# Kernel optimization log

Measured on AMD Instinct MI355X. Metric: run time of the kernel, lower is better.

The kernel has to match this reference:

```python
"""Hybrid diffusion / flow-matching backbone: DEPTH layers of one trunk with two parallel head groups per layer.

Group A is a chunked spatial-gating token MLP (gMLP style); group B is a bidirectional chunked gated linear attention (GLA). Both read the same adaLN-modulated, RMS-normalised input, and their outputs are concatenated into one output projection. The channel mixer is a dense SwiGLU FFN. Sandwich RMSNorm (pre and post) surrounds every sub-layer, and an adaLN gate scales each residual update. Context tokens form an un-noised prefix that runs through the same weights, modulated by c_ctx.

Inputs:
  x      (BATCH, SEQ, D_MODEL)      latent tokens, raster order over a GRID_W-wide grid
  c      (BATCH, D_MODEL)           per-sample conditioning vector
  ctx    (BATCH, CTX_LEN, D_MODEL)  context token sequence
  c_ctx  (D_MODEL,)                 learned conditioning vector for context tokens
  per-layer weights stacked along a leading DEPTH axis
Output: (BATCH, SEQ, D_MODEL) latent stream.
"""
import jax, jax.numpy as jnp
from jax import lax

D_MODEL = 2048
BATCH = 4
SEQ = 4096
DEPTH = 4

GRID_W = 64
CTX_LEN = 256
CHUNK = 128
ROWS_PER_CHUNK = CHUNK // GRID_W
MIX_W = D_MODEL
A_WIDTH = MIX_W // 2
A_HEADS = 8
A_HEAD_DIM = A_WIDTH // A_HEADS
B_WIDTH = MIX_W - A_WIDTH
B_HEADS = 4
B_DV = B_WIDTH // B_HEADS
B_DK = B_DV // 2
B_KEY_W = B_HEADS * B_DK
GATE_RANK = 16
GATE_TAU = 16.0
FFN_HIDDEN = -(-8 * D_MODEL // (3 * 256)) * 256
P_IN = 2 * A_WIDTH + 2 * B_KEY_W + 2 * B_WIDTH + 2 * GATE_RANK
EPS = 1e-6


def rms_norm(x, g):
    xf = x.astype(jnp.float32)
    y = xf * lax.rsqrt(jnp.mean(xf * xf, axis=-1, keepdims=True) + EPS)
    return (y * g.astype(jnp.float32)).astype(x.dtype)


def layer_norm(x, g, b):
    xf = x.astype(jnp.float32)
    mu = jnp.mean(xf, axis=-1, keepdims=True)
    var = jnp.mean(jnp.square(xf - mu), axis=-1, keepdims=True)
    y = (xf - mu) * lax.rsqrt(var + EPS)
    return (y * g.astype(jnp.float32) + b.astype(jnp.float32)).astype(x.dtype)


def modulate(h, shift, scale):
    return h * (1 + scale) + shift


def split_proj(p):
    sizes = (A_WIDTH, A_WIDTH, B_KEY_W, B_KEY_W, B_WIDTH, B_WIDTH, GATE_RANK, GATE_RANK)
    out, start = [], 0
    for s in sizes:
        out.append(p[..., start:start + s])
        start += s
    return out


def spatial_gating(u, v, ln_g, ln_b, w_s, b_s, n_chunks):
    bsz, length, _ = u.shape
    u = jax.nn.gelu(u).reshape(bsz, n_chunks, CHUNK, A_HEADS, A_HEAD_DIM)
    v = jax.nn.gelu(v).reshape(bsz, length, A_HEADS, A_HEAD_DIM)
    v = layer_norm(v, ln_g.reshape(A_HEADS, A_HEAD_DIM), ln_b.reshape(A_HEADS, A_HEAD_DIM))
    v = v.reshape(bsz, n_chunks, CHUNK, A_HEADS, A_HEAD_DIM)
    mixed = jnp.einsum('hij,bnjhd->bnihd', w_s, v) + b_s.T[None, None, :, :, None]
    return (u * mixed).reshape(bsz, length, A_WIDTH)


def gla_prep(q, k, v, d_f, d_b, wd2_f, bd_f, wd2_b, bd_b):
    bsz, length, _ = q.shape
    def heads(t, d):
        return t.astype(jnp.float32).reshape(bsz, length, B_HEADS, d)
    q = heads(q, B_DK) * (B_DK ** -0.5)
    k = heads(k, B_DK)
    v = heads(v, B_DV)
    la_f = heads(jax.nn.log_sigmoid((d_f @ wd2_f + bd_f).astype(jnp.float32)) / GATE_TAU, B_DK)
    la_b = heads(jax.nn.log_sigmoid((d_b @ wd2_b + bd_b).astype(jnp.float32)) / GATE_TAU, B_DK)
    return q, k, v, la_f, la_b


def gla_scan(q, k, v, log_a, s0):
    bsz, length, nh, _ = q.shape
    n = length // CHUNK
    def to_chunks(t):
        return t.reshape(bsz, n, CHUNK, nh, t.shape[-1]).transpose(1, 0, 3, 2, 4)
    tri = jnp.tril(jnp.ones((CHUNK, CHUNK), dtype=bool))[None, None, :, :, None]
    def step(s, inp):
        qc, kc, vc, gc = inp
        b = jnp.cumsum(gc, axis=2)
        b_last = b[:, :, -1:, :]
        rel = jnp.where(tri, b[:, :, :, None, :] - b[:, :, None, :, :], -jnp.inf)
        scores = jnp.einsum('bhid,bhjd,bhijd->bhij', qc, kc, jnp.exp(rel))
        o = jnp.einsum('bhij,bhje->bhie', scores, vc) + jnp.einsum('bhid,bhde->bhie', qc * jnp.exp(b), s)
        s = jnp.exp(b_last[:, :, 0, :, None]) * s + jnp.einsum('bhjd,bhje->bhde', kc * jnp.exp(b_last - b), vc)
        return s, o
    s_fin, o = lax.scan(step, s0, (to_chunks(q), to_chunks(k), to_chunks(v), to_chunks(log_a)))
    o = o.transpose(1, 0, 3, 2, 4).reshape(bsz, length, nh, -1)
    return o, s_fin


def bidir_gla(px, pc):
    qx, kx, vx, fx, bx = px
    qc, kc, vc, fc, bc = pc
    s0 = jnp.zeros((qx.shape[0], B_HEADS, B_DK, B_DV), jnp.float32)
    flip = lambda t: jnp.flip(t, axis=1)
    oc_f, sc_f = gla_scan(qc, kc, vc, fc, s0)
    ox_f, _ = gla_scan(qx, kx, vx, fx, sc_f)
    oc_b, sc_b = gla_scan(flip(qc), flip(kc), flip(vc), flip(bc), s0)
    ox_b, _ = gla_scan(flip(qx), flip(kx), flip(vx), flip(bx), sc_b)
    return ox_f + flip(ox_b), oc_f + flip(oc_b)


def gla_out(o, g, out_g):
    bsz, length = o.shape[:2]
    y = o * lax.rsqrt(jnp.mean(o * o, axis=-1, keepdims=True) + EPS) * out_g.astype(jnp.float32).reshape(B_HEADS, B_DV)
    return y.reshape(bsz, length, B_WIDTH).astype(g.dtype) * jax.nn.silu(g)


def swiglu(h, w_in, w_out):
    a, b = jnp.split(h @ w_in, 2, axis=-1)
    return (jax.nn.silu(a) * b) @ w_out


def trunk_layer(x, xc, c_act, cc_act, w_mod, b_mod, g_pre_mix, g_post_mix, g_pre_ffn, g_post_ffn, w_in, ln_g, ln_b, w_s, b_s, wd2_f, bd_f, wd2_b, bd_b, out_g, w_out, w_ffn_in, w_ffn_out, rows, update_ctx):
    mod_x = jnp.split((c_act @ w_mod + b_mod)[:, None, :], 6, axis=-1)
    mod_c = jnp.split(cc_act @ w_mod + b_mod, 6, axis=-1)
    hx = modulate(rms_norm(x, g_pre_mix), mod_x[0], mod_x[1])
    hc = modulate(rms_norm(xc, g_pre_mix), mod_c[0], mod_c[1])
    ux, vx, qx, kx, vvx, gx, dfx, dbx = split_proj(hx @ w_in)
    uc, vc, qc, kc, vvc, gc, dfc, dbc = split_proj(hc @ w_in)
    gla_x, gla_c = bidir_gla(gla_prep(qx, kx, vvx, dfx, dbx, wd2_f, bd_f, wd2_b, bd_b),
                             gla_prep(qc, kc, vvc, dfc, dbc, wd2_f, bd_f, wd2_b, bd_b))
    a_x = spatial_gating(ux, vx, ln_g, ln_b, w_s, b_s, rows // ROWS_PER_CHUNK)
    y_x = jnp.concatenate([a_x, gla_out(gla_x, gx, out_g)], axis=-1) @ w_out
    x = x + mod_x[2] * rms_norm(y_x, g_post_mix)
    f_x = swiglu(modulate(rms_norm(x, g_pre_ffn), mod_x[3], mod_x[4]), w_ffn_in, w_ffn_out)
    x = x + mod_x[5] * rms_norm(f_x, g_post_ffn)
    if update_ctx:
        a_c = spatial_gating(uc, vc, ln_g, ln_b, w_s, b_s, xc.shape[1] // CHUNK)
        y_c = jnp.concatenate([a_c, gla_out(gla_c, gc, out_g)], axis=-1) @ w_out
        xc = xc + mod_c[2] * rms_norm(y_c, g_post_mix)
        f_c = swiglu(modulate(rms_norm(xc, g_pre_ffn), mod_c[3], mod_c[4]), w_ffn_in, w_ffn_out)
        xc = xc + mod_c[5] * rms_norm(f_c, g_post_ffn)
    return x, xc


def setup_inputs(seed: int = 0) -> dict:
    key = jax.random.key(seed)
    ks = iter(jax.random.split(key, 32))
    f32 = jnp.float32
    def nrm(shape, scale=1.0):
        return jax.random.normal(next(ks), shape, f32) * scale
    def gain(shape):
        return 1.0 + nrm(shape, 0.05)
    L = DEPTH
    return {
        'x': nrm((BATCH, SEQ, D_MODEL)),
        'c': nrm((BATCH, D_MODEL)),
        'ctx': nrm((BATCH, CTX_LEN, D_MODEL)),
        'c_ctx': nrm((D_MODEL,)),
        'w_mod': nrm((L, D_MODEL, 6 * D_MODEL), 0.5 * D_MODEL ** -0.5),
        'b_mod': nrm((L, 6 * D_MODEL), 0.01),
        'g_pre_mix': gain((L, D_MODEL)),
        'g_post_mix': gain((L, D_MODEL)),
        'g_pre_ffn': gain((L, D_MODEL)),
        'g_post_ffn': gain((L, D_MODEL)),
        'w_in': nrm((L, D_MODEL, P_IN), D_MODEL ** -0.5),
        'gmlp_ln_g': gain((L, A_WIDTH)),
        'gmlp_ln_b': nrm((L, A_WIDTH), 0.01),
        'gmlp_ws': nrm((L, A_HEADS, CHUNK, CHUNK), CHUNK ** -0.5),
        'gmlp_bs': gain((L, A_HEADS, CHUNK)),
        'gla_wd2_fwd': nrm((L, GATE_RANK, B_KEY_W), GATE_RANK ** -0.5),
        'gla_bd_fwd': nrm((L, B_KEY_W), 0.1),
        'gla_wd2_bwd': nrm((L, GATE_RANK, B_KEY_W), GATE_RANK ** -0.5),
        'gla_bd_bwd': nrm((L, B_KEY_W), 0.1),
        'gla_out_g': gain((L, B_WIDTH)),
        'w_out': nrm((L, MIX_W, D_MODEL), MIX_W ** -0.5),
        'w_ffn_in': nrm((L, D_MODEL, 2 * FFN_HIDDEN), D_MODEL ** -0.5),
        'w_ffn_out': nrm((L, FFN_HIDDEN, D_MODEL), FFN_HIDDEN ** -0.5),
    }


def reference(x, c, ctx, c_ctx, w_mod, b_mod, g_pre_mix, g_post_mix, g_pre_ffn, g_post_ffn, w_in, gmlp_ln_g, gmlp_ln_b, gmlp_ws, gmlp_bs, gla_wd2_fwd, gla_bd_fwd, gla_wd2_bwd, gla_bd_bwd, gla_out_g, w_out, w_ffn_in, w_ffn_out):
    rows = x.shape[1] // GRID_W
    c_act = jax.nn.silu(c)
    cc_act = jax.nn.silu(c_ctx)
    xc = ctx
    for i in range(DEPTH):
        x, xc = trunk_layer(x, xc, c_act, cc_act, w_mod[i], b_mod[i], g_pre_mix[i], g_post_mix[i], g_pre_ffn[i], g_post_ffn[i], w_in[i], gmlp_ln_g[i], gmlp_ln_b[i], gmlp_ws[i], gmlp_bs[i], gla_wd2_fwd[i], gla_bd_fwd[i], gla_wd2_bwd[i], gla_bd_bwd[i], gla_out_g[i], w_out[i], w_ffn_in[i], w_ffn_out[i], rows, i < DEPTH - 1)
    return x
```

## Files before the change

### kernel.hip

```cpp
#include <hip/hip_runtime.h>
#include <cstdio>
#include <cstdint>
namespace pg8 {
#define PG8_LAS __attribute__((address_space(3)))
typedef unsigned short bf16_t;
typedef short bf16x8 __attribute__((ext_vector_type(8)));
typedef float f32x4 __attribute__((ext_vector_type(4)));
typedef unsigned u32x4 __attribute__((ext_vector_type(4)));
constexpr int BM = 256, BK = 64, HALF = 128, HTB = HALF * BK * 2  , STAGE_BYTES = 8 * HTB, NXCD = 8, WGM = 8;

__host__ __device__ __forceinline__ int lds_byte(int r, int c) { const int st = (r >> 4) * 2 + (c >> 5), rr = r & 15, cc = c & 31, ob = rr * 64 + cc * 2; return st * 1024 + (ob ^ (((ob >> 9) & 1) << 5)); }
__host__ __device__ __forceinline__ void stage_rc(int b, int& R, int& C) { const int st = b / 1024, sb = b % 1024, swz = sb ^ (((sb >> 9) & 1) << 5); R = (st >> 1) * 16 + swz / 64; C = (st & 1) * 32 + (swz % 64) / 2; }
__host__ __device__ __forceinline__ int perm32(int rho) { const int n = rho >> 4, i = rho & 15; return 8 * (i >> 2) + 4 * n + (i & 3); }

struct Unit { int pm, pn; };
struct Gemm { const bf16_t* A; const bf16_t* Bt; int M, N, K, pad; };

struct StaticOrder {
    int nM, nN, nwg, G, c;
    __host__ __device__ void init(int M, int N, int G_, int c_) { nM = M / BM; nN = N / BM; nwg = nM * nN; G = G_; c = c_; }
    __host__ __device__ bool next(int i, Unit& u) const {
        const long L = (long)i * G + c; if (L >= nwg) return false;
        int wgid = (int)L; { const int q = nwg / NXCD, r = nwg % NXCD, xcd = wgid % NXCD, off = wgid / NXCD; wgid = (xcd < r ? xcd * (q + 1) : r * (q + 1) + (xcd - r) * q) + off; }
        const int nig = WGM * nN, gid = wgid / nig, fm = gid * WGM, gsz = (nM - fm) < WGM ? (nM - fm) : WGM;
        u.pm = fm + ((wgid % nig) % gsz); u.pn = (wgid % nig) / gsz; return true;
    }
    __device__ __forceinline__ void a_ready(const Unit&) const {}
    __device__ __forceinline__ void done(const Unit&) const {}
};


__device__ __forceinline__ unsigned cvt_pk_bf16(float lo, float hi) { unsigned r; asm volatile("v_cvt_pk_bf16_f32 %0, %1, %2" : "=v"(r) : "v"(lo), "v"(hi)); return r; }
__device__ __forceinline__ float fast_sigmoid(float x) { return __builtin_amdgcn_rcpf(1.0f + __builtin_amdgcn_exp2f(-1.4426950408889634f * x)); }
__device__ __forceinline__ float gelu_tanh(float x) { const float y = 1.5957691216057308f * (x + 0.044715f * x * x * x); return x * fast_sigmoid(y); }
__device__ __forceinline__ float silu_f(float x) { return x * fast_sigmoid(x); }

struct EpiF32 {
    static constexpr bool PERM = false, AFTER_DRAIN = false;
    float* C; int ldc; int pad;
    __device__ __forceinline__ void operator()(const f32x4 (&acc)[2][2][4][2], const Unit& u, int wr, int wc, int fr, int fq) const {
        const int row0 = u.pm * BM + wr * 64 + fr, col0 = u.pn * BM + wc * 32 + 4 * fq;
#pragma unroll
        for (int ai = 0; ai < 2; ++ai)
#pragma unroll
            for (int m = 0; m < 4; ++m) { float* rowp = C + (size_t)(row0 + ai * HALF + m * 16) * ldc + col0;
#pragma unroll
                for (int bj = 0; bj < 2; ++bj)
#pragma unroll
                    for (int n = 0; n < 2; ++n) *(f32x4*)(rowp + bj * HALF + n * 16) = acc[ai][bj][m][n]; }
    }
};
struct EpiProj {
    static constexpr bool PERM = true, AFTER_DRAIN = false;
    bf16_t* O; int ldc; int ngelu;
    __device__ __forceinline__ void operator()(const f32x4 (&acc)[2][2][4][2], const Unit& u, int wr, int wc, int fr, int fq) const {
        const int row0 = u.pm * BM + wr * 64 + fr, col0 = u.pn * BM + wc * 32 + 8 * fq;
        const bool act = u.pn < ngelu;
#pragma unroll
        for (int ai = 0; ai < 2; ++ai)
#pragma unroll
            for (int m = 0; m < 4; ++m) { bf16_t* rowp = O + (size_t)(row0 + ai * HALF + m * 16) * ldc + col0;
#pragma unroll
                for (int bj = 0; bj < 2; ++bj) { f32x4 v0 = acc[ai][bj][m][0], v1 = acc[ai][bj][m][1];
                    if (act) {
#pragma unroll
                        for (int j = 0; j < 4; ++j) { v0[j] = gelu_tanh(v0[j]); v1[j] = gelu_tanh(v1[j]); } }
                    u32x4 w; w.x = cvt_pk_bf16(v0[0], v0[1]); w.y = cvt_pk_bf16(v0[2], v0[3]); w.z = cvt_pk_bf16(v1[0], v1[1]); w.w = cvt_pk_bf16(v1[2], v1[3]);
                    *(u32x4*)(rowp + bj * HALF) = w; } }
    }
};
struct EpiSwiglu {
    static constexpr bool PERM = true, AFTER_DRAIN = false;
    bf16_t* O; int ldc; int pad;
    __device__ __forceinline__ void operator()(const f32x4 (&acc)[2][2][4][2], const Unit& u, int wr, int wc, int fr, int fq) const {
        const int row0 = u.pm * BM + wr * 64 + fr, col0 = u.pn * HALF + wc * 32 + 8 * fq;
#pragma unroll
        for (int ai = 0; ai < 2; ++ai)
#pragma unroll
            for (int m = 0; m < 4; ++m) { bf16_t* rowp = O + (size_t)(row0 + ai * HALF + m * 16) * ldc + col0;
                f32x4 h0, h1;
#pragma unroll
                for (int j = 0; j < 4; ++j) { h0[j] = silu_f(acc[ai][0][m][0][j]) * acc[ai][1][m][0][j]; h1[j] = silu_f(acc[ai][0][m][1][j]) * acc[ai][1][m][1][j]; }
                u32x4 w; w.x = cvt_pk_bf16(h0[0], h0[1]); w.y = cvt_pk_bf16(h0[2], h0[3]); w.z = cvt_pk_bf16(h1[0], h1[1]); w.w = cvt_pk_bf16(h1[2], h1[3]);
                *(u32x4*)rowp = w; }
    }
};

template <class Epi, class Sched, bool ALIGN_EPI = false, bool SP2 = false>
__device__ __forceinline__ void gemm_phase(PG8_LAS unsigned char* lds, const Gemm g, const Sched& S, const Epi& E) {
    int tid_o = threadIdx.x; asm volatile("" : "+v"(tid_o));
    const int tid = tid_o, wid = __builtin_amdgcn_readfirstlane(tid >> 6), lane = tid & 63, wr = wid >> 2, wc = wid & 3, fr = lane & 15, fq = lane >> 4;
    const int K = g.K, nt = K / BK;
    unsigned voffA[2], voffB[2];
#pragma unroll
    for (int i = 0; i < 2; ++i) { int R, C; stage_rc(tid * 16 + i * 8192, R, C); const int Rb = Epi::PERM ? ((R & ~31) + perm32(R & 31)) : R;
        voffA[i] = (unsigned)(R * K + C) * 2u; voffB[i] = (unsigned)(Rb * K + C) * 2u; }
    const size_t kstep = (size_t)(BK * 2);
    const size_t hstep = (size_t)HALF * K * 2;
    const size_t tstep = 2 * hstep;
    const unsigned ldsw = (unsigned)wid * 1024u;
    const int aoff = lds_byte(wr * 64 + fr, fq * 8), boff = lds_byte(wc * 32 + fr, fq * 8);
#define PG8_SA(b, h) (((b) * 2 + (h)) * HTB)
#define PG8_SB(b, h) ((4 + (b) * 2 + (h)) * HTB)
#define PG8_STAGE(bufoff, gbase, voff) do { _Pragma("unroll") for (int _i = 0; _i < 2; ++_i) \
        __builtin_amdgcn_global_load_lds((const unsigned*)((const char*)(gbase) + (voff)[_i]), (PG8_LAS unsigned*)(lds + (bufoff) + ldsw + _i * 8192), 16, 0, 0); } while (0)
#define PG8_LDA(dst, b, h) do { _Pragma("unroll") for (int m = 0; m < 4; ++m) _Pragma("unroll") for (int k = 0; k < 2; ++k) dst[m][k] = *(const PG8_LAS bf16x8*)(lds + PG8_SA(b, h) + aoff + m * 2048 + k * 1024); } while (0)
#define PG8_LDB(dst, b, h) do { _Pragma("unroll") for (int n = 0; n < 2; ++n) _Pragma("unroll") for (int k = 0; k < 2; ++k) dst[n][k] = *(const PG8_LAS bf16x8*)(lds + PG8_SB(b, h) + boff + n * 2048 + k * 1024); } while (0)
#define PG8_MMA(ai, bj, At, Bt) do { __builtin_amdgcn_s_setprio(1); _Pragma("unroll") for (int m = 0; m < 4; ++m) _Pragma("unroll") for (int n = 0; n < 2; ++n) _Pragma("unroll") for (int k = 0; k < 2; ++k) \
        acc[ai][bj][m][n] = __builtin_amdgcn_mfma_f32_16x16x32_bf16(Bt[n][k], At[m][k], acc[ai][bj][m][n], 0, 0, 0); __builtin_amdgcn_s_setprio(0); } while (0)
#define PG8_WAIT_V(n) asm volatile("s_waitcnt vmcnt(" #n ")" ::: "memory")
#define PG8_WAIT_L(n) asm volatile("s_waitcnt lgkmcnt(" #n ")" ::: "memory")
#define PG8_BAR __builtin_amdgcn_s_barrier()
#define PG8_SCHED __builtin_amdgcn_sched_barrier(0)
    Unit cur, nxt; int ui = 0;
    if (!S.next(0, cur)) return;
    f32x4 acc[2][2][4][2];
#pragma unroll
    for (int a = 0; a < 2; ++a)
#pragma unroll
        for (int b = 0; b < 2; ++b)
#pragma unroll
            for (int m = 0; m < 4; ++m)
#pragma unroll
                for (int n = 0; n < 2; ++n) acc[a][b][m][n] = (f32x4){0.f, 0.f, 0.f, 0.f};
    bf16x8 At[4][2], B0[2][2], B1[2][2];
    const char* cA = (const char*)g.A + (size_t)cur.pm * tstep; const char* cB = (const char*)g.Bt + (size_t)cur.pn * tstep;
    S.a_ready(cur);
    if constexpr (SP2) {
        PG8_STAGE(PG8_SB(0, 0), cB, voffB); PG8_STAGE(PG8_SB(0, 1), cB + hstep, voffB); PG8_STAGE(PG8_SA(0, 0), cA, voffA); PG8_STAGE(PG8_SA(0, 1), cA + hstep, voffA);
        if (wr == 1) PG8_BAR;
        PG8_WAIT_V(2); PG8_BAR;
        PG8_STAGE(PG8_SB(1, 0), cB + kstep, voffB); PG8_STAGE(PG8_SA(1, 0), cA + kstep, voffA); PG8_STAGE(PG8_SB(1, 1), cB + hstep + kstep, voffB);
        PG8_WAIT_V(6); PG8_BAR;
    } else {
        PG8_STAGE(PG8_SB(0, 0), cB, voffB); PG8_STAGE(PG8_SA(0, 0), cA, voffA); PG8_STAGE(PG8_SB(0, 1), cB + hstep, voffB); PG8_STAGE(PG8_SA(0, 1), cA + hstep, voffA);
        if (wr == 1) PG8_BAR;
        PG8_WAIT_V(4); PG8_BAR;
        PG8_STAGE(PG8_SB(1, 0), cB + kstep, voffB); PG8_STAGE(PG8_SA(1, 0), cA + kstep, voffA); PG8_STAGE(PG8_SB(1, 1), cB + hstep + kstep, voffB);
        PG8_WAIT_V(6); PG8_BAR;
    }
    for (;;) {
        const bool has_next = S.next(ui + 1, nxt);
        const char* nA = has_next ? (const char*)g.A + (size_t)nxt.pm * tstep : cA; const char* nB = has_next ? (const char*)g.Bt + (size_t)nxt.pn * tstep : cB;
        for (int t = 0; t < nt; t += 2) {
            const bool last = (t == nt - 2);
            const char* a1 = cA + (size_t)(t + 1) * kstep;
            const char* a2 = last ? nA : cA + (size_t)(t + 2) * kstep; const char* b2 = last ? nB : cB + (size_t)(t + 2) * kstep;
            const char* a3 = a2 + kstep; const char* b3 = b2 + kstep;
            if (last && has_next) S.a_ready(nxt);
            if constexpr (SP2) {
            PG8_LDB(B0, 0, 0); PG8_LDB(B1, 0, 1); PG8_SCHED; PG8_LDA(At, 0, 0); PG8_STAGE(PG8_SA(1, 1), a1 + hstep, voffA);
            PG8_WAIT_V(8); PG8_WAIT_L(0); PG8_BAR; PG8_MMA(0, 0, At, B0); PG8_MMA(0, 1, At, B1); PG8_BAR; PG8_SCHED;
            PG8_LDA(At, 0, 1); PG8_STAGE(PG8_SB(0, 0), b2, voffB); PG8_STAGE(PG8_SB(0, 1), b2 + hstep, voffB); PG8_STAGE(PG8_SA(0, 0), a2, voffA);
            PG8_WAIT_V(8); PG8_WAIT_L(0); PG8_BAR; PG8_MMA(1, 0, At, B0); PG8_MMA(1, 1, At, B1); PG8_BAR; PG8_SCHED;
            PG8_LDB(B0, 1, 0); PG8_LDB(B1, 1, 1); PG8_SCHED; PG8_LDA(At, 1, 0); PG8_STAGE(PG8_SA(0, 1), a2 + hstep, voffA);
            PG8_WAIT_V(8); PG8_WAIT_L(0); PG8_BAR; PG8_MMA(0, 0, At, B0); PG8_MMA(0, 1, At, B1); PG8_BAR; PG8_SCHED;
            PG8_LDA(At, 1, 1); PG8_STAGE(PG8_SB(1, 0), b3, voffB); PG8_STAGE(PG8_SB(1, 1), b3 + hstep, voffB); PG8_STAGE(PG8_SA(1, 0), a3, voffA);
            PG8_WAIT_V(8); PG8_WAIT_L(0); PG8_BAR; PG8_MMA(1, 0, At, B0); PG8_MMA(1, 1, At, B1); PG8_BAR; PG8_SCHED;
            } else {
            PG8_LDB(B0, 0, 0); PG8_SCHED; PG8_LDA(At, 0, 0); PG8_STAGE(PG8_SA(1, 1), a1 + hstep, voffA);
            PG8_WAIT_L(8); PG8_BAR; PG8_WAIT_L(0); PG8_MMA(0, 0, At, B0); PG8_BAR; PG8_SCHED;
            PG8_LDB(B1, 0, 1); PG8_STAGE(PG8_SB(0, 0), b2, voffB);
            PG8_BAR; PG8_WAIT_L(0); PG8_MMA(0, 1, At, B1); PG8_BAR;
            PG8_LDA(At, 0, 1); PG8_STAGE(PG8_SA(0, 0), a2, voffA);
            PG8_BAR; PG8_WAIT_L(0); PG8_MMA(1, 0, At, B0); PG8_BAR; PG8_SCHED;
            PG8_STAGE(PG8_SB(0, 1), b2 + hstep, voffB);
            PG8_WAIT_V(6); PG8_BAR; PG8_MMA(1, 1, At, B1); PG8_BAR;
            PG8_LDB(B0, 1, 0); PG8_SCHED; PG8_LDA(At, 1, 0); PG8_STAGE(PG8_SA(0, 1), a2 + hstep, voffA);
            PG8_WAIT_L(8); PG8_BAR; PG8_WAIT_L(0); PG8_MMA(0, 0, At, B0); PG8_BAR; PG8_SCHED;
            PG8_LDB(B1, 1, 1); PG8_STAGE(PG8_SB(1, 0), b3, voffB);
            PG8_BAR; PG8_WAIT_L(0); PG8_MMA(0, 1, At, B1); PG8_BAR;
            PG8_LDA(At, 1, 1); PG8_STAGE(PG8_SA(1, 0), a3, voffA);
            PG8_BAR; PG8_WAIT_L(0); PG8_MMA(1, 0, At, B0); PG8_BAR; PG8_SCHED;
            PG8_STAGE(PG8_SB(1, 1), b3 + hstep, voffB);
            PG8_WAIT_V(6); PG8_BAR; PG8_MMA(1, 1, At, B1); PG8_BAR;
            }
        }
        if constexpr (ALIGN_EPI) { if (wr == 0) PG8_BAR; }
        if constexpr (!Epi::AFTER_DRAIN) { E(acc, cur, wr, wc, fr, fq); S.done(cur); }
        if (!has_next) break;
#pragma unroll
        for (int a = 0; a < 2; ++a)
#pragma unroll
            for (int b = 0; b < 2; ++b)
#pragma unroll
                for (int m = 0; m < 4; ++m)
#pragma unroll
                    for (int n = 0; n < 2; ++n) acc[a][b][m][n] = (f32x4){0.f, 0.f, 0.f, 0.f};
        cur = nxt; cA = nA; cB = nB; ++ui;
        if constexpr (ALIGN_EPI) { if (wr == 1) PG8_BAR; }
    }
    PG8_WAIT_V(0);
    if constexpr (!ALIGN_EPI) { if (wr == 0) PG8_BAR; }
    PG8_BAR;
    if constexpr (Epi::AFTER_DRAIN) { E.fused(acc, cur, wr, wc, fr, fq, lds, wid, lane); S.done(cur); }
#undef PG8_SA
#undef PG8_SB
#undef PG8_STAGE
#undef PG8_LDA
#undef PG8_LDB
#undef PG8_MMA
#undef PG8_WAIT_V
#undef PG8_WAIT_L
#undef PG8_BAR
#undef PG8_SCHED
}
}
#define XB_TMO      128
#define XB_XCNT(j)  (256  + 64 * (j))
#define XB_XSUB(j)  (1280 + 64 * (j))
#define XB_XGEN(j)  (2304 + 64 * (j))
#define XB_TOP      3328
#define XB_TOPGEN   3392
#define XCD_BAR_WORDS 3456
#define XB_SPIN_CAP (1u << 18)
#define LAS __attribute__((address_space(3)))

__device__ __forceinline__ unsigned xb_ld(unsigned* p)              { return __hip_atomic_load(p, __ATOMIC_RELAXED, __HIP_MEMORY_SCOPE_AGENT); }
__device__ __forceinline__ unsigned xb_add(unsigned* p, unsigned v) { return __hip_atomic_fetch_add(p, v, __ATOMIC_RELAXED, __HIP_MEMORY_SCOPE_AGENT); }
__device__ __forceinline__ unsigned xb_xcc_id() { return (unsigned)__builtin_amdgcn_s_getreg((3 << 11) | 20) & 0xFu; }
#define XB_SPIN(cond, bar) do { unsigned _sp = 0; while (cond) { __builtin_amdgcn_s_sleep(1); \
    if ((++_sp & 255u) == 0u) { if (xb_ld(&(bar)[XB_TMO])) break; if (_sp > XB_SPIN_CAP) { atomicAdd(&(bar)[XB_TMO], 1u); break; } } } } while (0)

struct XcdBarrier {
    unsigned* bar; unsigned x;
    volatile LAS unsigned* st;
};

__device__ __forceinline__ XcdBarrier xcd_barrier_post(unsigned* bar, volatile LAS unsigned* st) {
    XcdBarrier b; b.bar = bar; b.x = xb_xcc_id(); b.st = st;
    if (threadIdx.x == 0) (void)xb_add(&bar[XB_XCNT(b.x)], 1u);
    return b;
}
__device__ __forceinline__ void xcd_barrier_complete(unsigned* bar, unsigned x, unsigned& nloc, unsigned& nx) {
    const unsigned G = gridDim.x * gridDim.y * gridDim.z;
    unsigned sum, cnt, mine, sp = 0u;
    for (;;) {
        sum = 0u; cnt = 0u; mine = 0u;
#pragma unroll
        for (unsigned j = 0; j < 16; ++j) { const unsigned c = xb_ld(&bar[XB_XCNT(j)]); sum += c; cnt += (c > 0u) ? 1u : 0u; mine = (j == x) ? c : mine; }
        if (sum == G) break;
        __builtin_amdgcn_s_sleep(1);
        if ((++sp & 255u) == 0u) { if (xb_ld(&bar[XB_TMO])) break; if (sp > XB_SPIN_CAP) { atomicAdd(&bar[XB_TMO], 1u); break; } }
    }
    nloc = mine > 0u ? mine : 1u; nx = cnt > 0u ? cnt : 1u;
}

__device__ __forceinline__ void xcd_barrier(const XcdBarrier& b) {
    asm volatile("s_waitcnt vmcnt(0)" ::: "memory");
    __syncthreads();
    if (threadIdx.x == 0) {
        unsigned* bar = b.bar;
        __builtin_amdgcn_s_waitcnt(0);
        unsigned nloc = b.st[0], nx = b.st[1];
        if (nloc == 0u) { xcd_barrier_complete(bar, b.x, nloc, nx); b.st[0] = nloc; b.st[1] = nx; }
        const unsigned old = xb_add(&bar[XB_XSUB(b.x)], 1u);
        const unsigned gen = old / nloc;
        if (old + 1u == (gen + 1u) * nloc) {
            __builtin_amdgcn_fence(__ATOMIC_RELEASE, "agent");
            asm volatile("s_waitcnt vmcnt(0)" ::: "memory");
            const unsigned og = xb_add(&bar[XB_TOP], 1u);
            const unsigned tg = og / nx;
            if (og + 1u == (tg + 1u) * nx) xb_add(&bar[XB_TOPGEN], 1u);
            else XB_SPIN(xb_ld(&bar[XB_TOPGEN]) == tg, bar);
            __builtin_amdgcn_fence(__ATOMIC_ACQUIRE, "agent");
            xb_add(&bar[XB_XGEN(b.x)], 1u);
            asm volatile("s_waitcnt vmcnt(0)" ::: "memory");
        } else {
            XB_SPIN(xb_ld(&bar[XB_XGEN(b.x)]) == gen, bar);
            __builtin_amdgcn_fence(__ATOMIC_ACQUIRE, "agent");
            asm volatile("s_waitcnt vmcnt(0)" ::: "memory");
        }
    }
    __syncthreads();
}

typedef unsigned short bf16;
typedef float f32x4 __attribute__((ext_vector_type(4)));
typedef unsigned u32x4 __attribute__((ext_vector_type(4)));
typedef unsigned u32x2 __attribute__((ext_vector_type(2)));
constexpr int D = 2048, NB = 4, SEQ = 4096, NL = 4, CTX = 256, CH = 128;
constexpr int MX = NB * SEQ, MC = NB * CTX, M = MX + MC;
constexpr int PIN = 5152, NP = 5376, FF = 5632, NMOD = 6 * D;
constexpr int C_U = 0, C_V = 1024, C_Q = 2048, C_K = 2560, C_VV = 3072, C_G = 4096, C_DF = 5120, C_DB = 5136;
constexpr int NCHUNK = M / CH;
constexpr float EPS = 1e-6f;
constexpr size_t MiB = 1u << 20;
constexpr size_t WS_CTL = 0, WS_MOD = 1 * MiB, ZERO_BYTES = 2 * MiB, WS_WIN = 2 * MiB, WS_WOUT = WS_WIN + 84 * MiB, WS_WFI = WS_WOUT + 32 * MiB, WS_WFO = WS_WFI + 176 * MiB,
                 WS_X = WS_WFO + 88 * MiB, WS_H = WS_X + 136 * MiB, WS_P = WS_H + 68 * MiB, WS_CAT = WS_P + 179 * MiB, WS_Y = WS_CAT + 68 * MiB, WS_HID = WS_Y + 136 * MiB,
                 WS_DS = WS_HID + 187 * MiB, WS_SP = WS_DS + 136 * MiB, WS_DEC = WS_SP + 68 * MiB, WS_WSB = WS_DEC + 1 * MiB, WS_QK = WS_WSB + 1 * MiB, WS_END = WS_QK + 68 * MiB;
static_assert((size_t)NL * NP * D * 2 <= 84 * MiB && (size_t)NL * 2 * FF * D * 2 <= 176 * MiB && (size_t)NL * D * FF * 2 <= 88 * MiB && (size_t)M * NP * 2 <= 179 * MiB && (size_t)M * FF * 2 <= 187 * MiB, "ws map");
constexpr int CW_BAR = 4096;
constexpr int LDS_BYTES = 163840, MISC_OFF = LDS_BYTES - 256;

__device__ __forceinline__ float bf2f(bf16 b) { return __uint_as_float(((unsigned)b) << 16); }
__device__ __forceinline__ unsigned f2bf(float f) { unsigned u = __float_as_uint(f); return (u + 0x7fffu + ((u >> 16) & 1u)) >> 16; }
__device__ __forceinline__ unsigned pk2(float lo, float hi) { return f2bf(lo) | (f2bf(hi) << 16); }
__device__ __forceinline__ float wave_sum(float v) {
#pragma unroll
    for (int o = 1; o < 64; o <<= 1) v += __shfl_xor(v, o);
    return v;
}
__device__ __forceinline__ float sigmoid_acc(float x) { return 1.0f / (1.0f + __expf(-x)); }
__device__ __forceinline__ float silu_acc(float x) { return x * sigmoid_acc(x); }
__device__ __forceinline__ float log_sigmoid(float z) { return fminf(z, 0.f) - log1pf(__expf(-fabsf(z))); }
__device__ __forceinline__ int mod_row(int row) { return row < MX ? row / SEQ : NB; }
#define LDS_WAIT() asm volatile("s_waitcnt lgkmcnt(0)" ::: "memory")


__device__ __forceinline__ int map_col(int mode, int r) {
    if (mode == 0) return r;
    if (mode == 1) return r < PIN ? r : -1;
    const int pn = r >> 8, rr = r & 255; return rr < 128 ? pn * 128 + rr : FF + pn * 128 + (rr - 128);
}
__device__ __forceinline__ void transpose_item(const float* W, int K, int Nsrc, bf16* T, int n0, int c0, int k0, LAS float* scr, int lane) {
    if (c0 >= 0) {
#pragma unroll 8
        for (int i = 0; i < 32; ++i) { const int kk = 2 * i + (lane >> 5); scr[kk * 33 + (lane & 31)] = W[(size_t)(k0 + kk) * Nsrc + c0 + (lane & 31)]; }
    } else {
#pragma unroll 8
        for (int i = 0; i < 32; ++i) { const int kk = 2 * i + (lane >> 5); scr[kk * 33 + (lane & 31)] = 0.f; }
    }
    LDS_WAIT(); asm volatile("" ::: "memory");
    const int c = lane & 7;
#pragma unroll
    for (int j = 0; j < 4; ++j) { const int n = (lane >> 3) + 8 * j; const LAS float* s = scr + (8 * c) * 33 + n;
        u32x4 o; o.x = pk2(s[0 * 33], s[1 * 33]); o.y = pk2(s[2 * 33], s[3 * 33]); o.z = pk2(s[4 * 33], s[5 * 33]); o.w = pk2(s[6 * 33], s[7 * 33]);
        *(u32x4*)(T + (size_t)(n0 + n) * K + k0 + 8 * c) = o; }
    LDS_WAIT(); asm volatile("" ::: "memory");
}
__device__ __forceinline__ void conv_matrix(const float* W, bf16* T, int K, int Nsrc, int Ndst, int mode, int& it0, int gw, int ngw, LAS float* scr, int lane) {
    const int nblk = Ndst / 32, per_layer = (K / 64) * nblk, total = NL * per_layer;
    int first = ((gw - it0) % ngw + ngw) % ngw;
    for (int it = first; it < total; it += ngw) {
        const int l = it / per_layer, r = it % per_layer, kb = r / nblk, nb = r % nblk;
        transpose_item(W + (size_t)l * K * Nsrc, K, Nsrc, T + (size_t)l * Ndst * K, 32 * nb, map_col(mode, 32 * nb), 64 * kb, scr, lane);
    }
    it0 += total;
}
struct RowArgs { const float* xin_x; const float* xin_c; const bf16* Y; float* X; float* out; bf16* H; const float* modA; const float* modB; const float* gA; const float* gB; int mode; int write_h; int to_out; int pad; };
__device__ __forceinline__ void row_pass(const RowArgs& a, int row, int lane) {
    const int mr = mod_row(row);
    const float* xsrc = (a.mode == 2 || a.xin_x == nullptr) ? a.X + (size_t)row * D : (row < MX ? a.xin_x + (size_t)row * D : a.xin_c + (size_t)(row - MX) * D);
    f32x4 x[8];
#pragma unroll
    for (int j = 0; j < 8; ++j) x[j] = *(const f32x4*)(xsrc + 4 * lane + 256 * j);
    if (a.mode != 0) {
        const bf16* yr = a.Y + (size_t)row * D; const float* mg = a.modA + (size_t)mr * NMOD + (a.mode == 1 ? 2 : 5) * D;
        f32x4 y[8]; float ss = 0.f;
#pragma unroll
        for (int j = 0; j < 8; ++j) { const u32x2 yw = *(const u32x2*)(yr + 4 * lane + 256 * j); y[j] = (f32x4){__uint_as_float(yw.x << 16), __uint_as_float(yw.x & 0xffff0000u), __uint_as_float(yw.y << 16), __uint_as_float(yw.y & 0xffff0000u)}; ss += (y[j][0] * y[j][0] + y[j][1] * y[j][1]) + (y[j][2] * y[j][2] + y[j][3] * y[j][3]); }
        const float rstd = rsqrtf(wave_sum(ss) * (1.f / D) + EPS);
#pragma unroll
        for (int j = 0; j < 8; ++j) { const f32x4 g = *(const f32x4*)(a.gA + 4 * lane + 256 * j), mm = *(const f32x4*)(mg + 4 * lane + 256 * j); x[j] = x[j] + mm * (y[j] * rstd * g); }
        float* dst = (a.to_out && row < MX) ? a.out + (size_t)row * D : a.X + (size_t)row * D;
        if (!(a.to_out && row >= MX)) {
#pragma unroll
            for (int j = 0; j < 8; ++j) *(f32x4*)(dst + 4 * lane + 256 * j) = x[j]; }
    }
    if (a.write_h) {
        float ss = 0.f;
#pragma unroll
        for (int j = 0; j < 8; ++j) ss += (x[j][0] * x[j][0] + x[j][1] * x[j][1]) + (x[j][2] * x[j][2] + x[j][3] * x[j][3]);
        const float rstd = rsqrtf(wave_sum(ss) * (1.f / D) + EPS);
        const float* msh = (a.mode == 1 ? a.modA + (size_t)mr * NMOD + 3 * D : a.modB + (size_t)mr * NMOD);
        const float* msc = msh + D;
        bf16* hr = a.H + (size_t)row * D;
#pragma unroll
        for (int j = 0; j < 8; ++j) { const f32x4 g = *(const f32x4*)(a.gB + 4 * lane + 256 * j), sh = *(const f32x4*)(msh + 4 * lane + 256 * j), sc = *(const f32x4*)(msc + 4 * lane + 256 * j);
            const f32x4 h = (x[j] * rstd * g) * (sc + 1.0f) + sh; u32x2 w; w.x = pk2(h[0], h[1]); w.y = pk2(h[2], h[3]); *(u32x2*)(hr + 4 * lane + 256 * j) = w; }
    }
}

__device__ __forceinline__ void gmlp_unit_simple(const bf16* P, bf16* CAT, const float* ln_g, const float* ln_b, const float* ws, const float* bs, int cid, int h, LAS float* vln, int tid) {
    { const int j = tid >> 2, qd = tid & 3; const bf16* vp = P + (size_t)(cid * CH + j) * NP + C_V + h * 128 + qd * 32;
      float v[32]; float s = 0.f;
#pragma unroll
      for (int i = 0; i < 4; ++i) { const u32x4 w = *(const u32x4*)(vp + 8 * i);
#pragma unroll
          for (int e = 0; e < 4; ++e) { v[8 * i + 2 * e] = __uint_as_float(w[e] << 16); v[8 * i + 2 * e + 1] = __uint_as_float(w[e] & 0xffff0000u); } }
#pragma unroll
      for (int i = 0; i < 32; ++i) s += v[i];
      s += __shfl_xor(s, 1); s += __shfl_xor(s, 2); const float mu = s * (1.f / 128.f); float q = 0.f;
#pragma unroll
      for (int i = 0; i < 32; ++i) { v[i] -= mu; q += v[i] * v[i]; }
      q += __shfl_xor(q, 1); q += __shfl_xor(q, 2); const float rstd = rsqrtf(q * (1.f / 128.f) + EPS);
#pragma unroll
      for (int i = 0; i < 32; ++i) { const int d = qd * 32 + i; vln[j * CH + d] = v[i] * rstd * ln_g[h * 128 + d] + ln_b[h * 128 + d]; } }
    __syncthreads();
    const int d = tid & 127, ig = __builtin_amdgcn_readfirstlane(tid >> 7);
    for (int ii = 0; ii < 32; ++ii) { const int i = ig * 32 + ii; const float* wr = ws + ((size_t)h * CH + i) * CH; float acc = 0.f;
#pragma unroll 16
        for (int j = 0; j < CH; ++j) acc += wr[j] * vln[j * CH + d];
        const size_t row = (size_t)cid * CH + i; const float u = bf2f(P[row * NP + C_U + h * 128 + d]);
        CAT[row * D + h * 128 + d] = (bf16)f2bf(u * (acc + bs[h * CH + i])); }
    __syncthreads();
}


typedef short bf16x8 __attribute__((ext_vector_type(8)));
typedef short s16x4 __attribute__((ext_vector_type(4)));
typedef short v4i16_t __attribute__((ext_vector_type(4)));
constexpr int PQ = 288, PV = 544;
constexpr int L_QT = 0, L_KT = 36864, L_ST = 0, L_V = 73728, L_DF = 143360, L_TOT = 151552;
__device__ __forceinline__ s16x4 tr_read(const LAS unsigned char* p) { return __builtin_bit_cast(s16x4, __builtin_amdgcn_ds_read_tr16_b64_v4i16((LAS v4i16_t*)p)); }
__device__ __forceinline__ bf16x8 cat8(s16x4 lo, s16x4 hi) { return (bf16x8){lo[0], lo[1], lo[2], lo[3], hi[0], hi[1], hi[2], hi[3]}; }
__device__ __forceinline__ float logsig_fast(float z) { return fminf(z, 0.f) - __logf(1.0f + __expf(-fabsf(z))); }
__device__ __forceinline__ f32x4 mfma16(bf16x8 a, bf16x8 b, f32x4 c) { return __builtin_amdgcn_mfma_f32_16x16x32_bf16(a, b, c, 0, 0, 0); }

__device__ __forceinline__ void v_tile_issue(const bf16* P, int cid, int h, u32x4 (&vr)[8], int tid) {
#pragma unroll
    for (int i = 0; i < 8; ++i) { const int idx = tid + 512 * i, row = idx >> 5, ch = idx & 31; vr[i] = *(const u32x4*)(P + (size_t)(cid * CH + row) * NP + C_VV + h * 256 + ch * 8); }
}
__device__ __forceinline__ void v_tile_park(const u32x4 (&vr)[8], LAS unsigned char* V, int tid) {
#pragma unroll
    for (int i = 0; i < 8; ++i) { const int idx = tid + 512 * i, row = idx >> 5, ch = idx & 31; *(LAS u32x4*)(V + row * PV + ch * 16) = vr[i]; }
}
__device__ __forceinline__ void gla_prep(const bf16* P, const float* wd2, const float* bd, float* dec_out, int cid, int h, int dir, LAS unsigned char* lds, int tid) {
    LAS float* DF = (LAS float*)(lds + L_DF); LAS float* TOT = (LAS float*)(lds + L_TOT);
    LAS bf16* QT = (LAS bf16*)(lds + L_QT); LAS bf16* KT = (LAS bf16*)(lds + L_KT);
    asm volatile("" : "+v"(tid));
    const int d = tid & 127, seg = tid >> 7;
    u32x4 rk[4], rq[4];
#pragma unroll
    for (int i = 0; i < 4; ++i) { const int idx = tid + 512 * i, row = idx >> 4, ch = idx & 15; const bf16* pr = P + (size_t)(cid * CH + row) * NP + h * 128 + ch * 8;
        rk[i] = *(const u32x4*)(pr + C_K); rq[i] = *(const u32x4*)(pr + C_Q); }
    { const int j = tid >> 2, r0 = (tid & 3) * 4; const u32x2 w = *(const u32x2*)(P + (size_t)(cid * CH + j) * NP + (dir ? C_DB : C_DF) + r0);
      const f32x4 f = {__uint_as_float(w.x << 16), __uint_as_float(w.x & 0xffff0000u), __uint_as_float(w.y << 16), __uint_as_float(w.y & 0xffff0000u)}; *(LAS f32x4*)(DF + j * 16 + r0) = f; }
    float wd[16];
#pragma unroll
    for (int r = 0; r < 16; ++r) wd[r] = wd2[r * 512 + h * 128 + d];
    const float bdv = bd[h * 128 + d];
    __syncthreads();
    float bl[32]; float run = 0.f;
#pragma unroll
    for (int jj = 0; jj < 32; ++jj) { const int pos = 32 * seg + jj, j = dir ? 127 - pos : pos; const LAS f32x4* dfp = (const LAS f32x4*)(DF + j * 16);
        const f32x4 a = dfp[0], b = dfp[1], c = dfp[2], e = dfp[3];
        float z = bdv;
        z += a[0] * wd[0]; z += a[1] * wd[1]; z += a[2] * wd[2]; z += a[3] * wd[3]; z += b[0] * wd[4]; z += b[1] * wd[5]; z += b[2] * wd[6]; z += b[3] * wd[7];
        z += c[0] * wd[8]; z += c[1] * wd[9]; z += c[2] * wd[10]; z += c[3] * wd[11]; z += e[0] * wd[12]; z += e[1] * wd[13]; z += e[2] * wd[14]; z += e[3] * wd[15];
        run += logsig_fast(z) * (1.f / 16.f); bl[jj] = run; }
    TOT[seg * 128 + d] = run;
#pragma unroll
    for (int i = 0; i < 4; ++i) { const int idx = tid + 512 * i, row = idx >> 4, ch = idx & 15;
        *(LAS u32x4*)((LAS unsigned char*)KT + row * PQ + ch * 16) = rk[i]; *(LAS u32x4*)((LAS unsigned char*)QT + row * PQ + ch * 16) = rq[i]; }
    __syncthreads();
    float off = 0.f, tot = 0.f;
#pragma unroll
    for (int s = 0; s < 4; ++s) { const float t = TOT[s * 128 + d]; tot += t; off += (s < seg) ? t : 0.f; }
    if (seg == 0) { const float dc = __expf(tot); dec_out[d] = dc; DF[d] = dc; }
#pragma unroll
    for (int jj = 0; jj < 32; ++jj) { const int pos = 32 * seg + jj, j = dir ? 127 - pos : pos; const float b = bl[jj] + off;
        const float k = bf2f(KT[j * (PQ / 2) + d]), q = bf2f(QT[j * (PQ / 2) + d]), eb = __expf(b);
        QT[j * (PQ / 2) + d] = (bf16)f2bf(q * 0.08838834764831845f * eb); KT[j * (PQ / 2) + d] = (bf16)f2bf(k * __builtin_amdgcn_rcpf(eb)); }
}
__device__ __forceinline__ void gla_g1_unit(const bf16* P, const float* wd2, const float* bd, bf16* DS, float* DEC, bf16* QKG, int cid, int h, int dir, LAS unsigned char* lds, int tid, int lane, int wave) {
    const int unit = (cid * 4 + h) * 2 + dir;
    asm volatile("" : "+v"(tid));
    u32x4 vr[8]; v_tile_issue(P, cid, h, vr, tid);
    gla_prep(P, wd2, bd, DEC + (size_t)unit * 128, cid, h, dir, lds, tid);
    v_tile_park(vr, lds + L_V, tid);
    __syncthreads();
    int t2 = tid; asm volatile("" : "+v"(t2)); (void)lane;
    const int wdb = wave >> 1, we = wave & 1, g = (t2 >> 4) & 3, li = t2 & 15, q = li >> 2, p = li & 3;
    const LAS unsigned char* QT = lds + L_QT; const LAS unsigned char* KT = lds + L_KT; const LAS unsigned char* V = lds + L_V;
    { bf16* dst = QKG + (size_t)unit * 32768;
#pragma unroll
      for (int i = 0; i < 4; ++i) { const int idx = t2 + 512 * i, row = idx >> 4, ch = idx & 15;
          *(u32x4*)(dst + row * 128 + ch * 8) = *(const LAS u32x4*)(QT + row * PQ + ch * 16); *(u32x4*)(dst + 16384 + row * 128 + ch * 8) = *(const LAS u32x4*)(KT + row * PQ + ch * 16); } }
    f32x4 acc[2][8];
#pragma unroll
    for (int dt = 0; dt < 2; ++dt)
#pragma unroll
        for (int et = 0; et < 8; ++et) acc[dt][et] = (f32x4){0.f, 0.f, 0.f, 0.f};
#pragma unroll
    for (int ks = 0; ks < 4; ++ks) { const int row = 32 * ks + 8 * g + q;
        bf16x8 X[2], Y[8];
#pragma unroll
        for (int dt = 0; dt < 2; ++dt) X[dt] = cat8(tr_read(KT + row * PQ + (32 * wdb + 16 * dt + 4 * p) * 2), tr_read(KT + (row + 4) * PQ + (32 * wdb + 16 * dt + 4 * p) * 2));
#pragma unroll
        for (int et = 0; et < 8; ++et) Y[et] = cat8(tr_read(V + row * PV + (128 * we + 16 * et + 4 * p) * 2), tr_read(V + (row + 4) * PV + (128 * we + 16 * et + 4 * p) * 2));
#pragma unroll
        for (int et = 0; et < 8; ++et) { acc[0][et] = mfma16(X[0], Y[et], acc[0][et]); acc[1][et] = mfma16(X[1], Y[et], acc[1][et]); } }
    const LAS float* DECL = (const LAS float*)(lds + L_DF);
#pragma unroll
    for (int dt = 0; dt < 2; ++dt) { const int d0 = 32 * wdb + 16 * dt + 4 * g; const f32x4 dc = *(const LAS f32x4*)(DECL + d0);
#pragma unroll
        for (int et = 0; et < 8; ++et) { const int e = 128 * we + 16 * et + li; const f32x4 v = acc[dt][et] * dc; u32x2 w; w.x = pg8::cvt_pk_bf16(v[0], v[1]); w.y = pg8::cvt_pk_bf16(v[2], v[3]); *(u32x2*)(DS + ((size_t)unit * 256 + e) * 128 + d0) = w; } }
    __syncthreads();
}
__device__ __forceinline__ int gla_chain_cid(int s, int b, int dir) { return dir ? (s < 2 ? 128 + 2 * b + (1 - s) : 32 * b + 31 - (s - 2)) : (s < 2 ? 128 + 2 * b + s : 32 * b + (s - 2)); }
__device__ __forceinline__ void gla_g2_item(const bf16* DS, const float* DEC, bf16* SP, int item) {
    const int chain = item >> 13, ed = item & 8191, b = chain >> 3, h = (chain >> 1) & 3, dir = chain & 1, e = ed >> 5, d0 = (ed & 31) * 4;
    f32x4 S = {0.f, 0.f, 0.f, 0.f};
#pragma unroll 2
    for (int s = 0; s < 34; ++s) { const int cid = gla_chain_cid(s, b, dir), unit = (cid * 4 + h) * 2 + dir; const size_t off = ((size_t)unit * 256 + e) * 128 + d0;
        const f32x4 dec = *(const f32x4*)(DEC + (size_t)unit * 128 + d0); const u32x2 dw = *(const u32x2*)(DS + off);
        const f32x4 ds = {__uint_as_float(dw.x << 16), __uint_as_float(dw.x & 0xffff0000u), __uint_as_float(dw.y << 16), __uint_as_float(dw.y & 0xffff0000u)};
        u32x2 w; w.x = pk2(S[0], S[1]); w.y = pk2(S[2], S[3]); *(u32x2*)(SP + off) = w;
        S = dec * S + ds; }
}
__device__ __forceinline__ void qk_issue(const bf16* QKG, int unit, u32x4 (&r)[8], int tid) {
#pragma unroll
    for (int i = 0; i < 8; ++i) r[i] = *(const u32x4*)(QKG + (size_t)unit * 32768 + (size_t)(tid + 512 * i) * 8);
}
__device__ __forceinline__ void qk_park(const u32x4 (&r)[8], LAS unsigned char* lds, int tid) {
#pragma unroll
    for (int i = 0; i < 8; ++i) { const int idx = tid + 512 * i; *(LAS u32x4*)(lds + L_QT + (idx >> 4) * PQ + (idx & 15) * 16) = r[i]; }
}
__device__ __forceinline__ void gla_g3_unit(const bf16* P, const bf16* QKG, const bf16* SP, const float* out_g, bf16* CAT, int cid, int h, LAS unsigned char* lds, int tid, int lane, int wave) {
    asm volatile("" : "+v"(tid));
    const int w = wave; (void)lane;
    const LAS unsigned char* QT = lds + L_QT; const LAS unsigned char* KT = lds + L_KT; LAS unsigned char* ST = lds + L_ST; const LAS unsigned char* V = lds + L_V;
    static_assert(L_KT == L_QT + 128 * PQ, "q~ and k~ tiles are adjacent");
    { u32x4 vr[8], qk[8]; v_tile_issue(P, cid, h, vr, tid); qk_issue(QKG, (cid * 4 + h) * 2, qk, tid); v_tile_park(vr, lds + L_V, tid); qk_park(qk, lds, tid); }
    __syncthreads();
    f32x4 o[16];
#pragma unroll
    for (int et = 0; et < 16; ++et) o[et] = (f32x4){0.f, 0.f, 0.f, 0.f};
    u32x4 qk1[8];
#pragma unroll
    for (int dir = 0; dir < 2; ++dir) {
        const int unit = (cid * 4 + h) * 2 + dir;
        int t2 = tid; asm volatile("" : "+v"(t2));
        const int g = (t2 >> 4) & 3, li = t2 & 15, q = li >> 2, p = li & 3;
        u32x4 sp[8];
#pragma unroll
        for (int i = 0; i < 8; ++i) sp[i] = *(const u32x4*)(SP + (size_t)unit * 32768 + (size_t)(tid + 512 * i) * 8);
        bf16x8 Yq[4];
#pragma unroll
        for (int ks = 0; ks < 4; ++ks) Yq[ks] = *(const LAS bf16x8*)(QT + (16 * w + li) * PQ + (32 * ks + 8 * g) * 2);
        bf16x8 Pf[4];
#pragma unroll
        for (int kp = 0; kp < 4; ++kp) {
            f32x4 s0 = {0.f, 0.f, 0.f, 0.f}, s1 = {0.f, 0.f, 0.f, 0.f};
            const int t0 = 2 * kp, t1 = 2 * kp + 1;
            const bool a0 = dir ? (t0 >= w) : (t0 <= w), a1 = dir ? (t1 >= w) : (t1 <= w);
            if (a0 && a1) {
                bf16x8 K0[4], K1[4];
#pragma unroll
                for (int ks = 0; ks < 4; ++ks) { K0[ks] = *(const LAS bf16x8*)(KT + (16 * t0 + li) * PQ + (32 * ks + 8 * g) * 2); K1[ks] = *(const LAS bf16x8*)(KT + (16 * t1 + li) * PQ + (32 * ks + 8 * g) * 2); }
#pragma unroll
                for (int ks = 0; ks < 4; ++ks) { s0 = mfma16(K0[ks], Yq[ks], s0); s1 = mfma16(K1[ks], Yq[ks], s1); }
            } else if (a0) {
                bf16x8 K0[4];
#pragma unroll
                for (int ks = 0; ks < 4; ++ks) K0[ks] = *(const LAS bf16x8*)(KT + (16 * t0 + li) * PQ + (32 * ks + 8 * g) * 2);
#pragma unroll
                for (int ks = 0; ks < 4; ++ks) s0 = mfma16(K0[ks], Yq[ks], s0);
            } else if (a1) {
                bf16x8 K1[4];
#pragma unroll
                for (int ks = 0; ks < 4; ++ks) K1[ks] = *(const LAS bf16x8*)(KT + (16 * t1 + li) * PQ + (32 * ks + 8 * g) * 2);
#pragma unroll
                for (int ks = 0; ks < 4; ++ks) s1 = mfma16(K1[ks], Yq[ks], s1);
            }
            if (t0 == w) {
#pragma unroll
                for (int r = 0; r < 4; ++r) { const bool keep = dir ? (4 * g + r >= li) : (4 * g + r <= li); s0[r] = keep ? s0[r] : 0.f; } }
            if (t1 == w) {
#pragma unroll
                for (int r = 0; r < 4; ++r) { const bool keep = dir ? (4 * g + r >= li) : (4 * g + r <= li); s1[r] = keep ? s1[r] : 0.f; } }
            u32x4 pw; pw.x = pg8::cvt_pk_bf16(s0[0], s0[1]); pw.y = pg8::cvt_pk_bf16(s0[2], s0[3]); pw.z = pg8::cvt_pk_bf16(s1[0], s1[1]); pw.w = pg8::cvt_pk_bf16(s1[2], s1[3]);
            Pf[kp] = __builtin_bit_cast(bf16x8, pw);
        }
#pragma unroll
        for (int kp = 0; kp < 4; ++kp) {
            const bool act = dir ? (2 * kp + 1 >= w) : (2 * kp <= w);
            if (act) {
#pragma unroll
                for (int hf = 0; hf < 2; ++hf) {
                    bf16x8 Xv[8];
#pragma unroll
                    for (int i = 0; i < 8; ++i) { const int et = 8 * hf + i; Xv[i] = cat8(tr_read(V + (32 * kp + 4 * g + q) * PV + (16 * et + 4 * p) * 2), tr_read(V + (32 * kp + 16 + 4 * g + q) * PV + (16 * et + 4 * p) * 2)); }
#pragma unroll
                    for (int i = 0; i < 8; ++i) o[8 * hf + i] = mfma16(Xv[i], Pf[kp], o[8 * hf + i]);
                }
            }
        }
        __syncthreads();
#pragma unroll
        for (int i = 0; i < 8; ++i) { const int idx = tid + 512 * i; *(LAS u32x4*)(ST + (idx >> 4) * PQ + (idx & 15) * 16) = sp[i]; }
        if (dir == 0) qk_issue(QKG, unit + 1, qk1, tid);
        __syncthreads();
#pragma unroll
        for (int ks = 0; ks < 4; ++ks)
#pragma unroll
            for (int hf = 0; hf < 2; ++hf) {
                bf16x8 Xs[8];
#pragma unroll
                for (int i = 0; i < 8; ++i) Xs[i] = *(const LAS bf16x8*)(ST + (16 * (8 * hf + i) + li) * PQ + (32 * ks + 8 * g) * 2);
#pragma unroll
                for (int i = 0; i < 8; ++i) o[8 * hf + i] = mfma16(Xs[i], Yq[ks], o[8 * hf + i]);
            }
        __syncthreads();
        if (dir == 0) { qk_park(qk1, lds, tid); __syncthreads(); }
    }
    int t3 = tid; asm volatile("" : "+v"(t3));
    const int g = (t3 >> 4) & 3, li = t3 & 15;
    float ss = 0.f;
#pragma unroll
    for (int et = 0; et < 16; ++et) ss += (o[et][0] * o[et][0] + o[et][1] * o[et][1]) + (o[et][2] * o[et][2] + o[et][3] * o[et][3]);
    ss += __shfl_xor(ss, 16); ss += __shfl_xor(ss, 32);
    const float rstd = rsqrtf(ss * (1.f / 256.f) + EPS);
    const size_t row = (size_t)cid * CH + 16 * w + li;
#pragma unroll
    for (int et = 0; et < 16; ++et) { const int e0 = h * 256 + 16 * et + 4 * g; const f32x4 gg = *(const f32x4*)(out_g + e0); const u32x2 gw = *(const u32x2*)(P + row * NP + C_G + e0);
        const float g0 = __uint_as_float(gw.x << 16), g1 = __uint_as_float(gw.x & 0xffff0000u), g2 = __uint_as_float(gw.y << 16), g3 = __uint_as_float(gw.y & 0xffff0000u);
        u32x2 ow; ow.x = pk2(o[et][0] * rstd * gg[0] * silu_acc(g0), o[et][1] * rstd * gg[1] * silu_acc(g1)); ow.y = pk2(o[et][2] * rstd * gg[2] * silu_acc(g2), o[et][3] * rstd * gg[3] * silu_acc(g3));
        *(u32x2*)(CAT + row * D + 1024 + e0) = ow; }
}

__device__ __forceinline__ void gmlp_unit_fast(const bf16* P, bf16* CAT, const float* ln_g, const float* ln_b, const bf16* WSB, const float* bs, int cid, int h, LAS unsigned char* lds, int tid, int wave) {
    asm volatile("" : "+v"(tid));
    LAS unsigned char* VL = lds;
    const int g = (tid >> 4) & 3, li = tid & 15, q = li >> 2, p = li & 3, w = wave;
    const size_t row = (size_t)cid * CH + 16 * w + li;
    bf16x8 Yw[4]; u32x2 uw[8];
#pragma unroll
    for (int ks = 0; ks < 4; ++ks) Yw[ks] = *(const bf16x8*)(WSB + ((size_t)(h * CH + 16 * w + li)) * CH + 32 * ks + 8 * g);
#pragma unroll
    for (int dt = 0; dt < 8; ++dt) uw[dt] = *(const u32x2*)(P + row * NP + C_U + h * 128 + 16 * dt + 4 * g);
    const float bsv = bs[h * CH + 16 * w + li];
    { const int j = tid >> 2, qd = tid & 3; const bf16* vp = P + (size_t)(cid * CH + j) * NP + C_V + h * 128 + qd * 32;
      float v[32]; float s = 0.f;
#pragma unroll
      for (int i = 0; i < 4; ++i) { const u32x4 w = *(const u32x4*)(vp + 8 * i);
#pragma unroll
          for (int e = 0; e < 4; ++e) { v[8 * i + 2 * e] = __uint_as_float(w[e] << 16); v[8 * i + 2 * e + 1] = __uint_as_float(w[e] & 0xffff0000u); } }
#pragma unroll
      for (int i = 0; i < 32; ++i) s += v[i];
      s += __shfl_xor(s, 1); s += __shfl_xor(s, 2); const float mu = s * (1.f / 128.f); float q = 0.f;
#pragma unroll
      for (int i = 0; i < 32; ++i) { v[i] -= mu; q += v[i] * v[i]; }
      q += __shfl_xor(q, 1); q += __shfl_xor(q, 2); const float rstd = rsqrtf(q * (1.f / 128.f) + EPS);
      const float* gp = ln_g + h * 128 + qd * 32; const float* bp = ln_b + h * 128 + qd * 32;
#pragma unroll
      for (int i = 0; i < 4; ++i) { const f32x4 g0 = *(const f32x4*)(gp + 8 * i), g1 = *(const f32x4*)(gp + 8 * i + 4), b0 = *(const f32x4*)(bp + 8 * i), b1 = *(const f32x4*)(bp + 8 * i + 4);
          u32x4 o; o.x = pk2(v[8 * i + 0] * rstd * g0[0] + b0[0], v[8 * i + 1] * rstd * g0[1] + b0[1]); o.y = pk2(v[8 * i + 2] * rstd * g0[2] + b0[2], v[8 * i + 3] * rstd * g0[3] + b0[3]);
          o.z = pk2(v[8 * i + 4] * rstd * g1[0] + b1[0], v[8 * i + 5] * rstd * g1[1] + b1[1]); o.w = pk2(v[8 * i + 6] * rstd * g1[2] + b1[2], v[8 * i + 7] * rstd * g1[3] + b1[3]);
          *(LAS u32x4*)(VL + j * PQ + (qd * 32 + 8 * i) * 2) = o; } }
    __syncthreads();
    f32x4 acc[8];
#pragma unroll
    for (int dt = 0; dt < 8; ++dt) acc[dt] = (f32x4){0.f, 0.f, 0.f, 0.f};
#pragma unroll
    for (int ks = 0; ks < 4; ++ks) {
        bf16x8 X[8];
#pragma unroll
        for (int dt = 0; dt < 8; ++dt) X[dt] = cat8(tr_read(VL + (32 * ks + 8 * g + q) * PQ + (16 * dt + 4 * p) * 2), tr_read(VL + (32 * ks + 8 * g + q + 4) * PQ + (16 * dt + 4 * p) * 2));
#pragma unroll
        for (int dt = 0; dt < 8; ++dt) acc[dt] = mfma16(X[dt], Yw[ks], acc[dt]);
    }
#pragma unroll
    for (int dt = 0; dt < 8; ++dt) { const int c0 = h * 128 + 16 * dt + 4 * g;
        const float u0 = __uint_as_float(uw[dt].x << 16), u1 = __uint_as_float(uw[dt].x & 0xffff0000u), u2 = __uint_as_float(uw[dt].y << 16), u3 = __uint_as_float(uw[dt].y & 0xffff0000u);
        u32x2 ow; ow.x = pk2(u0 * (acc[dt][0] + bsv), u1 * (acc[dt][1] + bsv)); ow.y = pk2(u2 * (acc[dt][2] + bsv), u3 * (acc[dt][3] + bsv));
        *(u32x2*)(CAT + row * D + c0) = ow; }
    __syncthreads();
}

constexpr int NPH = 2 + 9 * NL;
struct Args { const float* in[23]; float* out; unsigned char* ws; int ph_lo, ph_hi, li, pad; };

#ifndef DUP_MASK
#define DUP_MASK 0
#endif
#define REP(bit) for (int rep_ = 0; rep_ < (((DUP_MASK) >> (bit)) & 1) + 1; ++rep_)
#define IN(k) (lo <= (k) && (k) < hi)
#define PHASE_IDS() int tid = tid0; asm volatile("" : "+v"(tid)); const int lane = tid & 63, wave = __builtin_amdgcn_readfirstlane(tid >> 6), gw = bid * 8 + wave, ngw = G * 8; (void)lane; (void)gw; (void)ngw
#define SEAM(k) do { if (IN(k) && IN((k) + 1)) xcd_barrier(bar); } while (0)
template <int l> __device__ __forceinline__ void run_layer(const Args& a, LAS unsigned char* lds, const XcdBarrier& bar, int tid0, int G, int bid, int lo, int hi) {
    unsigned char* ws = a.ws;
    const float* x = a.in[0]; const float* ctx = a.in[2];
    const float* g_pre_mix = a.in[6]; const float* g_post_mix = a.in[7]; const float* g_pre_ffn = a.in[8]; const float* g_post_ffn = a.in[9];
    const float* ln_g = a.in[11]; const float* ln_b = a.in[12]; const float* gws = a.in[13]; const float* gbs = a.in[14];
    const float* wd2f = a.in[15]; const float* bdf = a.in[16]; const float* wd2b = a.in[17]; const float* bdb = a.in[18];
    const float* out_g = a.in[19];
    float* MOD = (float*)(ws + WS_MOD); bf16* WIN = (bf16*)(ws + WS_WIN); bf16* WOUT = (bf16*)(ws + WS_WOUT); bf16* WFI = (bf16*)(ws + WS_WFI); bf16* WFO = (bf16*)(ws + WS_WFO);
    float* X = (float*)(ws + WS_X); bf16* H = (bf16*)(ws + WS_H); bf16* P = (bf16*)(ws + WS_P); bf16* CAT = (bf16*)(ws + WS_CAT); bf16* Y = (bf16*)(ws + WS_Y); bf16* HID = (bf16*)(ws + WS_HID);
    bf16* DS = (bf16*)(ws + WS_DS); bf16* SP = (bf16*)(ws + WS_SP); float* DEC = (float*)(ws + WS_DEC); bf16* WSB = (bf16*)(ws + WS_WSB); bf16* QKG = (bf16*)(ws + WS_QK);
        const int pb = 2 + 9 * l;
        const float* modl = MOD + (size_t)l * 5 * NMOD;
        if (IN(pb + 0)) REP(1) { pg8::Gemm g{H, WIN + (size_t)l * NP * D, M, NP, D}; pg8::StaticOrder S; S.init(M, NP, G, bid); pg8::EpiProj E{P, NP, 8};
            pg8::gemm_phase<pg8::EpiProj, pg8::StaticOrder, true, true>(lds, g, S, E); }
        SEAM(pb + 0);
        if (IN(pb + 1)) REP(2) { PHASE_IDS();
            for (int u = bid; u < NCHUNK * 8; u += G)
                gmlp_unit_fast(P, CAT, ln_g + l * 1024, ln_b + l * 1024, WSB + (size_t)l * 8 * CH * CH, gbs + l * 8 * CH, u >> 3, u & 7, lds, tid, wave);
            for (int u = bid; u < NCHUNK * 8; u += G) { const int dir = u & 1, h = (u >> 1) & 3, cid = u >> 3;
                gla_g1_unit(P, (dir ? wd2b : wd2f) + l * 16 * 512, (dir ? bdb : bdf) + l * 512, DS, DEC, QKG, cid, h, dir, lds, tid, lane, wave); }
        }
        SEAM(pb + 1);
        if (IN(pb + 2)) REP(3) { PHASE_IDS();
            for (int it = bid * 512 + tid; it < 32 * 8192; it += G * 512) gla_g2_item(DS, DEC, SP, it);
        }
        SEAM(pb + 2);
        if (IN(pb + 3)) REP(4) { PHASE_IDS();
            for (int u = bid; u < NCHUNK * 4; u += G)
                gla_g3_unit(P, QKG, SP, out_g + l * 1024, CAT, u >> 2, u & 3, lds, tid, lane, wave);
        }
        SEAM(pb + 3);
        if (IN(pb + 4)) REP(5) { pg8::Gemm g{CAT, WOUT + (size_t)l * D * D, M, D, D}; pg8::StaticOrder S; S.init(M, D, G, bid); pg8::EpiProj E{Y, D, 0};
            pg8::gemm_phase<pg8::EpiProj, pg8::StaticOrder, true, true>(lds, g, S, E); }
        SEAM(pb + 4);
        if (IN(pb + 5)) { PHASE_IDS();
            RowArgs r{}; r.xin_x = l == 0 ? x : nullptr; r.xin_c = l == 0 ? ctx : nullptr; r.Y = Y; r.X = X; r.H = H; r.modA = modl; r.gA = g_post_mix + l * D; r.gB = g_pre_ffn + l * D; r.mode = 1; r.write_h = 1;
            for (int row = gw; row < M; row += ngw) row_pass(r, row, lane);
        }
        SEAM(pb + 5);
        if (IN(pb + 6)) REP(6) { pg8::Gemm g{H, WFI + (size_t)l * 2 * FF * D, M, 2 * FF, D}; pg8::StaticOrder S; S.init(M, 2 * FF, G, bid); pg8::EpiSwiglu E{HID, FF};
            pg8::gemm_phase<pg8::EpiSwiglu, pg8::StaticOrder, true, true>(lds, g, S, E); }
        SEAM(pb + 6);
        if (IN(pb + 7)) REP(7) { pg8::Gemm g{HID, WFO + (size_t)l * D * FF, M, D, FF}; pg8::StaticOrder S; S.init(M, D, G, bid); pg8::EpiProj E{Y, D, 0};
            pg8::gemm_phase<pg8::EpiProj, pg8::StaticOrder, true, true>(lds, g, S, E); }
        SEAM(pb + 7);
        if (IN(pb + 8)) { PHASE_IDS();
            RowArgs r{}; r.Y = Y; r.X = X; r.out = a.out; r.H = H; r.modA = modl; r.modB = modl + 5 * NMOD; r.gA = g_post_ffn + l * D; r.gB = g_pre_mix + (l + 1 < NL ? l + 1 : l) * D; r.mode = 2; r.write_h = (l + 1 < NL); r.to_out = (l + 1 == NL);
            for (int row = gw; row < M; row += ngw) row_pass(r, row, lane);
        }
        SEAM(pb + 8);
}
__global__ void __launch_bounds__(512, 2) mega(Args a) {
    extern __shared__ __attribute__((aligned(16))) unsigned char lds_raw[];
    LAS unsigned char* lds = (LAS unsigned char*)lds_raw;
    const int tid0 = threadIdx.x;
    const int G = gridDim.x, bid = blockIdx.x;
    volatile LAS unsigned* MISC = (volatile LAS unsigned*)(lds + MISC_OFF);
    if (tid0 < 32) MISC[tid0] = 0u;
    __syncthreads();
    unsigned char* ws = a.ws;
    const int lo = a.ph_lo, hi = a.ph_hi;
    XcdBarrier bar; bar.bar = (unsigned*)(ws + WS_CTL) + CW_BAR + a.li * XCD_BAR_WORDS; bar.x = 0; bar.st = nullptr;
    if (hi - lo > 1) bar = xcd_barrier_post((unsigned*)(ws + WS_CTL) + CW_BAR + a.li * XCD_BAR_WORDS, MISC + 8);
    const float* x = a.in[0]; const float* c = a.in[1]; const float* ctx = a.in[2]; const float* cctx = a.in[3];
    const float* w_mod = a.in[4]; const float* b_mod = a.in[5];
    const float* g_pre_mix = a.in[6]; const float* g_post_mix = a.in[7]; const float* g_pre_ffn = a.in[8]; const float* g_post_ffn = a.in[9];
    const float* w_in = a.in[10]; const float* ln_g = a.in[11]; const float* ln_b = a.in[12]; const float* gws = a.in[13]; const float* gbs = a.in[14];
    const float* wd2f = a.in[15]; const float* bdf = a.in[16]; const float* wd2b = a.in[17]; const float* bdb = a.in[18];
    const float* out_g = a.in[19]; const float* w_out = a.in[20]; const float* w_fi = a.in[21]; const float* w_fo = a.in[22];
    float* MOD = (float*)(ws + WS_MOD); bf16* WIN = (bf16*)(ws + WS_WIN); bf16* WOUT = (bf16*)(ws + WS_WOUT); bf16* WFI = (bf16*)(ws + WS_WFI); bf16* WFO = (bf16*)(ws + WS_WFO);
    float* X = (float*)(ws + WS_X); bf16* H = (bf16*)(ws + WS_H); bf16* P = (bf16*)(ws + WS_P); bf16* CAT = (bf16*)(ws + WS_CAT); bf16* Y = (bf16*)(ws + WS_Y); bf16* HID = (bf16*)(ws + WS_HID);
    bf16* DS = (bf16*)(ws + WS_DS); bf16* SP = (bf16*)(ws + WS_SP); float* DEC = (float*)(ws + WS_DEC); bf16* WSB = (bf16*)(ws + WS_WSB); bf16* QKG = (bf16*)(ws + WS_QK);

    if (IN(0)) REP(0) { PHASE_IDS();
        LAS float* act = (LAS float*)(lds + 8 * 8448);
        for (int i = tid; i < 5 * D; i += 512) { const int r = i / D, k = i % D; const float v = r < NB ? c[r * D + k] : cctx[k]; act[i] = silu_acc(v); }
        __syncthreads();
        for (int item = wave * G + bid; item < NL * (NMOD / 32); item += ngw) {
            const int cg = item % (NMOD / 32), l = item / (NMOD / 32), kq = lane >> 3;
            const int j = cg * 32 + 4 * (lane & 7);
            const float* w = w_mod + ((size_t)l * D + kq) * NMOD + j;
            f32x4 a0 = {0.f, 0.f, 0.f, 0.f}, a1 = a0, a2 = a0, a3 = a0, a4 = a0;
#pragma unroll 8
            for (int i = 0; i < D / 8; ++i) { const f32x4 xv = *(const f32x4*)(w + (size_t)(8 * i) * NMOD); const int k = 8 * i + kq;
                a0 += xv * act[0 * D + k]; a1 += xv * act[1 * D + k]; a2 += xv * act[2 * D + k]; a3 += xv * act[3 * D + k]; a4 += xv * act[4 * D + k]; }
#pragma unroll
            for (int t = 0; t < 4; ++t) {
#pragma unroll
                for (int o = 8; o < 64; o <<= 1) { a0[t] += __shfl_xor(a0[t], o); a1[t] += __shfl_xor(a1[t], o); a2[t] += __shfl_xor(a2[t], o); a3[t] += __shfl_xor(a3[t], o); a4[t] += __shfl_xor(a4[t], o); } }
            if (kq == 0) { const f32x4 bb = *(const f32x4*)(b_mod + (size_t)l * NMOD + j); float* o = MOD + (size_t)l * 5 * NMOD + j;
                *(f32x4*)(o) = a0 + bb; *(f32x4*)(o + NMOD) = a1 + bb; *(f32x4*)(o + 2 * NMOD) = a2 + bb; *(f32x4*)(o + 3 * NMOD) = a3 + bb; *(f32x4*)(o + 4 * NMOD) = a4 + bb; }
        }
        for (int it = bid * 512 + tid; it < NL * 8 * CH * CH / 8; it += G * 512) { const f32x4 a0 = *(const f32x4*)(gws + (size_t)it * 8), a1 = *(const f32x4*)(gws + (size_t)it * 8 + 4);
            u32x4 o; o.x = pk2(a0[0], a0[1]); o.y = pk2(a0[2], a0[3]); o.z = pk2(a1[0], a1[1]); o.w = pk2(a1[2], a1[3]); *(u32x4*)(WSB + (size_t)it * 8) = o; }
        LAS float* scr = (LAS float*)(lds + wave * 8448);
        int it0 = 0;
        conv_matrix(w_in, WIN, D, PIN, NP, 1, it0, gw, ngw, scr, lane);
        conv_matrix(w_out, WOUT, D, D, D, 0, it0, gw, ngw, scr, lane);
        conv_matrix(w_fi, WFI, D, 2 * FF, 2 * FF, 2, it0, gw, ngw, scr, lane);
        conv_matrix(w_fo, WFO, FF, D, D, 0, it0, gw, ngw, scr, lane);
    }
    SEAM(0);
    if (IN(1)) { PHASE_IDS();
        RowArgs r{}; r.xin_x = x; r.xin_c = ctx; r.X = X; r.H = H; r.modB = MOD; r.gB = g_pre_mix; r.mode = 0; r.write_h = 1;
        for (int row = gw; row < M; row += ngw) row_pass(r, row, lane);
    }
    SEAM(1);
    run_layer<0>(a, lds, bar, tid0, G, bid, lo, hi);
    run_layer<1>(a, lds, bar, tid0, G, bid, lo, hi);
    run_layer<2>(a, lds, bar, tid0, G, bid, lo, hi);
    run_layer<3>(a, lds, bar, tid0, G, bid, lo, hi);
#undef IN
#undef SEAM
}

#ifndef MK_SPLIT
#define MK_SPLIT 0
#endif
extern "C" void kernel_launch(void* const* d_in, const int* in_sizes, int n_in, void* d_out, int out_size, void* d_ws, size_t ws_size, hipStream_t stream) {
    static int grid = 0;
    if (grid == 0) {
        if (n_in != 23 || ws_size < WS_END || out_size != MX * D) { fprintf(stderr, "kernel_launch: unexpected shapes (n_in %d, ws %zu, out %d)\n", n_in, ws_size, out_size); grid = -1; return; }
        int dev = 0, cus = 0, per_cu = 0;
        if (hipGetDevice(&dev) != hipSuccess || hipDeviceGetAttribute(&cus, hipDeviceAttributeMultiprocessorCount, dev) != hipSuccess) { grid = -1; return; }
        if (hipFuncSetAttribute((const void*)mega, hipFuncAttributeMaxDynamicSharedMemorySize, LDS_BYTES) != hipSuccess) { fprintf(stderr, "kernel_launch: hipFuncSetAttribute failed\n"); grid = -1; return; }
        if (hipOccupancyMaxActiveBlocksPerMultiprocessor(&per_cu, (const void*)mega, 512, LDS_BYTES) != hipSuccess || per_cu < 1) { fprintf(stderr, "kernel_launch: occupancy query says %d\n", per_cu); }
        (void)hipGetLastError();
        grid = cus;
    }
    if (grid < 0) return;
    (void)hipMemsetAsync((char*)d_ws + WS_CTL, 0, ZERO_BYTES, stream);
    Args a{};
    for (int i = 0; i < 23; ++i) a.in[i] = (const float*)d_in[i];
    a.out = (float*)d_out; a.ws = (unsigned char*)d_ws;
#if MK_SPLIT
    for (int p = 0; p < NPH; ++p) { a.ph_lo = p; a.ph_hi = p + 1; a.li = 0; hipLaunchKernelGGL(mega, dim3(grid), dim3(512), LDS_BYTES, stream, a); }
#else
    a.ph_lo = 0; a.ph_hi = NPH; a.li = 0;
    hipLaunchKernelGGL(mega, dim3(grid), dim3(512), LDS_BYTES, stream, a);
#endif
}
```

Baseline: 8.143 ms.

## Skip dead context work in last layer, split-K context GEMMs, precompute row vectors

The last layer now processes only latent rows: no context chunks in the gMLP/GLA output stages, and the FFN and row passes run with MX rows, because the context stream is discarded after the final layer. In the other layers the context-token slices of the output-projection and FFN-down GEMMs run as an 8-way split-K into fp32 partial buffers. The row pass sums those partials directly, which also avoids a bf16 rounding. The row passes precompute modulation×gain vectors into LDS, process two rows per wave for more memory parallelism, and use nontemporal loads and stores, as does the weight conversion. This trades extra fp32 partial-buffer traffic and scheduling complexity for less redundant work and better load balance on the small context GEMMs.

```diff
diff --git a/kernel.hip b/kernel.hip
--- a/kernel.hip
+++ b/kernel.hip
@@ -13,8 +13,8 @@
 __host__ __device__ __forceinline__ void stage_rc(int b, int& R, int& C) { const int st = b / 1024, sb = b % 1024, swz = sb ^ (((sb >> 9) & 1) << 5); R = (st >> 1) * 16 + swz / 64; C = (st & 1) * 32 + (swz % 64) / 2; }
 __host__ __device__ __forceinline__ int perm32(int rho) { const int n = rho >> 4, i = rho & 15; return 8 * (i >> 2) + 4 * n + (i & 3); }
 
-struct Unit { int pm, pn; };
-struct Gemm { const bf16_t* A; const bf16_t* Bt; int M, N, K, pad; };
+struct Unit { int pm, pn, koff, ks; };
+struct Gemm { const bf16_t* A; const bf16_t* Bt; int M, N, K, ld; };
 
 struct StaticOrder {
     int nM, nN, nwg, G, c;
@@ -23,10 +23,20 @@
         const long L = (long)i * G + c; if (L >= nwg) return false;
         int wgid = (int)L; { const int q = nwg / NXCD, r = nwg % NXCD, xcd = wgid % NXCD, off = wgid / NXCD; wgid = (xcd < r ? xcd * (q + 1) : r * (q + 1) + (xcd - r) * q) + off; }
         const int nig = WGM * nN, gid = wgid / nig, fm = gid * WGM, gsz = (nM - fm) < WGM ? (nM - fm) : WGM;
-        u.pm = fm + ((wgid % nig) % gsz); u.pn = (wgid % nig) / gsz; return true;
+        u.pm = fm + ((wgid % nig) % gsz); u.pn = (wgid % nig) / gsz; u.koff = 0; u.ks = 0; return true;
     }
     __device__ __forceinline__ void a_ready(const Unit&) const {}
     __device__ __forceinline__ void done(const Unit&) const {}
+    __device__ __forceinline__ int nt(int full) const { return full; }
+};
+struct SplitOrder {
+    int nN, ntiles, c, kt0, ktn;
+    __host__ __device__ void init(int nM, int nN_, int KT, int c_) { nN = nN_; ntiles = nM * nN_; c = c_; const int ks = c / ntiles, base = (KT / 8) & ~1, rem = KT - 8 * base, nbig = rem / 2;
+        ktn = base + (ks >= 8 - nbig ? 2 : 0); kt0 = ks * base + (ks > 8 - nbig ? 2 * (ks - (8 - nbig)) : 0); }
+    __host__ __device__ bool next(int i, Unit& u) const { if (i != 0 || c >= 8 * ntiles) return false; const int t = c % ntiles; u.pm = t / nN; u.pn = t % nN; u.ks = c / ntiles; u.koff = kt0 * BK * 2; return true; }
+    __device__ __forceinline__ void a_ready(const Unit&) const {}
+    __device__ __forceinline__ void done(const Unit&) const {}
+    __device__ __forceinline__ int nt(int) const { return ktn; }
 };
 
 
@@ -44,6 +54,21 @@
         for (int ai = 0; ai < 2; ++ai)
 #pragma unroll
             for (int m = 0; m < 4; ++m) { float* rowp = C + (size_t)(row0 + ai * HALF + m * 16) * ldc + col0;
+#pragma unroll
+                for (int bj = 0; bj < 2; ++bj)
+#pragma unroll
+                    for (int n = 0; n < 2; ++n) *(f32x4*)(rowp + bj * HALF + n * 16) = acc[ai][bj][m][n]; }
+    }
+};
+struct EpiPartF32 {
+    static constexpr bool PERM = false, AFTER_DRAIN = false;
+    float* C; int ldc; int pad; size_t split_stride;
+    __device__ __forceinline__ void operator()(const f32x4 (&acc)[2][2][4][2], const Unit& u, int wr, int wc, int fr, int fq) const {
+        const int row0 = u.pm * BM + wr * 64 + fr, col0 = u.pn * BM + wc * 32 + 4 * fq; float* base = C + (size_t)u.ks * split_stride;
+#pragma unroll
+        for (int ai = 0; ai < 2; ++ai)
+#pragma unroll
+            for (int m = 0; m < 4; ++m) { float* rowp = base + (size_t)(row0 + ai * HALF + m * 16) * ldc + col0;
 #pragma unroll
                 for (int bj = 0; bj < 2; ++bj)
 #pragma unroll
@@ -90,7 +115,7 @@
 __device__ __forceinline__ void gemm_phase(PG8_LAS unsigned char* lds, const Gemm g, const Sched& S, const Epi& E) {
     int tid_o = threadIdx.x; asm volatile("" : "+v"(tid_o));
     const int tid = tid_o, wid = __builtin_amdgcn_readfirstlane(tid >> 6), lane = tid & 63, wr = wid >> 2, wc = wid & 3, fr = lane & 15, fq = lane >> 4;
-    const int K = g.K, nt = K / BK;
+    const int K = g.ld, nt = S.nt(g.K / BK);
     unsigned voffA[2], voffB[2];
 #pragma unroll
     for (int i = 0; i < 2; ++i) { int R, C; stage_rc(tid * 16 + i * 8192, R, C); const int Rb = Epi::PERM ? ((R & ~31) + perm32(R & 31)) : R;
@@ -124,7 +149,7 @@
 #pragma unroll
                 for (int n = 0; n < 2; ++n) acc[a][b][m][n] = (f32x4){0.f, 0.f, 0.f, 0.f};
     bf16x8 At[4][2], B0[2][2], B1[2][2];
-    const char* cA = (const char*)g.A + (size_t)cur.pm * tstep; const char* cB = (const char*)g.Bt + (size_t)cur.pn * tstep;
+    const char* cA = (const char*)g.A + (size_t)cur.pm * tstep + cur.koff; const char* cB = (const char*)g.Bt + (size_t)cur.pn * tstep + cur.koff;
     S.a_ready(cur);
     if constexpr (SP2) {
         PG8_STAGE(PG8_SB(0, 0), cB, voffB); PG8_STAGE(PG8_SB(0, 1), cB + hstep, voffB); PG8_STAGE(PG8_SA(0, 0), cA, voffA); PG8_STAGE(PG8_SA(0, 1), cA + hstep, voffA);
@@ -141,7 +166,7 @@
     }
     for (;;) {
         const bool has_next = S.next(ui + 1, nxt);
-        const char* nA = has_next ? (const char*)g.A + (size_t)nxt.pm * tstep : cA; const char* nB = has_next ? (const char*)g.Bt + (size_t)nxt.pn * tstep : cB;
+        const char* nA = has_next ? (const char*)g.A + (size_t)nxt.pm * tstep + nxt.koff : cA; const char* nB = has_next ? (const char*)g.Bt + (size_t)nxt.pn * tstep + nxt.koff : cB;
         for (int t = 0; t < nt; t += 2) {
             const bool last = (t == nt - 2);
             const char* a1 = cA + (size_t)(t + 1) * kstep;
@@ -288,7 +313,7 @@
 constexpr size_t MiB = 1u << 20;
 constexpr size_t WS_CTL = 0, WS_MOD = 1 * MiB, ZERO_BYTES = 2 * MiB, WS_WIN = 2 * MiB, WS_WOUT = WS_WIN + 84 * MiB, WS_WFI = WS_WOUT + 32 * MiB, WS_WFO = WS_WFI + 176 * MiB,
                  WS_X = WS_WFO + 88 * MiB, WS_H = WS_X + 136 * MiB, WS_P = WS_H + 68 * MiB, WS_CAT = WS_P + 179 * MiB, WS_Y = WS_CAT + 68 * MiB, WS_HID = WS_Y + 136 * MiB,
-                 WS_DS = WS_HID + 187 * MiB, WS_SP = WS_DS + 136 * MiB, WS_DEC = WS_SP + 68 * MiB, WS_WSB = WS_DEC + 1 * MiB, WS_QK = WS_WSB + 1 * MiB, WS_END = WS_QK + 68 * MiB;
+                 WS_DS = WS_HID + 187 * MiB, WS_SP = WS_DS + 136 * MiB, WS_DEC = WS_SP + 68 * MiB, WS_WSB = WS_DEC + 1 * MiB, WS_QK = WS_WSB + 1 * MiB, WS_YP = WS_QK + 68 * MiB, WS_END = WS_YP + 64 * MiB;
 static_assert((size_t)NL * NP * D * 2 <= 84 * MiB && (size_t)NL * 2 * FF * D * 2 <= 176 * MiB && (size_t)NL * D * FF * 2 <= 88 * MiB && (size_t)M * NP * 2 <= 179 * MiB && (size_t)M * FF * 2 <= 187 * MiB, "ws map");
 constexpr int CW_BAR = 4096;
 constexpr int LDS_BYTES = 163840, MISC_OFF = LDS_BYTES - 256;
@@ -316,7 +341,7 @@
 __device__ __forceinline__ void transpose_item(const float* W, int K, int Nsrc, bf16* T, int n0, int c0, int k0, LAS float* scr, int lane) {
     if (c0 >= 0) {
 #pragma unroll 8
-        for (int i = 0; i < 32; ++i) { const int kk = 2 * i + (lane >> 5); scr[kk * 33 + (lane & 31)] = W[(size_t)(k0 + kk) * Nsrc + c0 + (lane & 31)]; }
+        for (int i = 0; i < 32; ++i) { const int kk = 2 * i + (lane >> 5); scr[kk * 33 + (lane & 31)] = __builtin_nontemporal_load(W + (size_t)(k0 + kk) * Nsrc + c0 + (lane & 31)); }
     } else {
 #pragma unroll 8
         for (int i = 0; i < 32; ++i) { const int kk = 2 * i + (lane >> 5); scr[kk * 33 + (lane & 31)] = 0.f; }
@@ -326,7 +351,7 @@
 #pragma unroll
     for (int j = 0; j < 4; ++j) { const int n = (lane >> 3) + 8 * j; const LAS float* s = scr + (8 * c) * 33 + n;
         u32x4 o; o.x = pk2(s[0 * 33], s[1 * 33]); o.y = pk2(s[2 * 33], s[3 * 33]); o.z = pk2(s[4 * 33], s[5 * 33]); o.w = pk2(s[6 * 33], s[7 * 33]);
-        *(u32x4*)(T + (size_t)(n0 + n) * K + k0 + 8 * c) = o; }
+        __builtin_nontemporal_store(o, (u32x4*)(T + (size_t)(n0 + n) * K + k0 + 8 * c)); }
     LDS_WAIT(); asm volatile("" ::: "memory");
 }
 __device__ __forceinline__ void conv_matrix(const float* W, bf16* T, int K, int Nsrc, int Ndst, int mode, int& it0, int gw, int ngw, LAS float* scr, int lane) {
@@ -338,38 +363,95 @@
     }
     it0 += total;
 }
-struct RowArgs { const float* xin_x; const float* xin_c; const bf16* Y; float* X; float* out; bf16* H; const float* modA; const float* modB; const float* gA; const float* gB; int mode; int write_h; int to_out; int pad; };
-__device__ __forceinline__ void row_pass(const RowArgs& a, int row, int lane) {
-    const int mr = mod_row(row);
-    const float* xsrc = (a.mode == 2 || a.xin_x == nullptr) ? a.X + (size_t)row * D : (row < MX ? a.xin_x + (size_t)row * D : a.xin_c + (size_t)(row - MX) * D);
-    f32x4 x[8];
-#pragma unroll
-    for (int j = 0; j < 8; ++j) x[j] = *(const f32x4*)(xsrc + 4 * lane + 256 * j);
+struct RowArgs { const float* xin_x; const float* xin_c; const float* YP; const bf16* Y; float* X; float* out; bf16* H; const float* modA; const float* modB; const float* gA; const float* gB; int mode; int write_h; int to_out; int pad; };
+__device__ __forceinline__ void row_vectors(const RowArgs& a, LAS float* VEC, int tid) {
+    for (int i = tid; i < 5 * (D / 4); i += 512) { const int r = i / (D / 4), c = (i % (D / 4)) * 4;
+        if (a.mode != 0) { const f32x4 m = *(const f32x4*)(a.modA + (size_t)r * NMOD + (a.mode == 1 ? 2 : 5) * D + c), g = *(const f32x4*)(a.gA + c); *(LAS f32x4*)(VEC + (r * 3 + 0) * D + c) = m * g; }
+        if (a.write_h) { const float* msh = (a.mode == 1 ? a.modA + (size_t)r * NMOD + 3 * D : a.modB + (size_t)r * NMOD);
+            const f32x4 sh = *(const f32x4*)(msh + c), sc = *(const f32x4*)(msh + D + c), g = *(const f32x4*)(a.gB + c);
+            *(LAS f32x4*)(VEC + (r * 3 + 1) * D + c) = g * (sc + 1.0f); *(LAS f32x4*)(VEC + (r * 3 + 2) * D + c) = sh; } }
+}
+__device__ __forceinline__ const float* row_xsrc(const RowArgs& a, int row) {
+    return (a.mode == 2 || a.xin_x == nullptr) ? a.X + (size_t)row * D : (row < MX ? a.xin_x + (size_t)row * D : a.xin_c + (size_t)(row - MX) * D);
+}
+__device__ __forceinline__ void row_finish(const RowArgs& a, int row, int lane, f32x4 (&x)[8], const f32x4 (&y)[8], const LAS float* VEC) {
+    const LAS float* V0 = VEC + (mod_row(row) * 3) * D + 4 * lane;
     if (a.mode != 0) {
-        const bf16* yr = a.Y + (size_t)row * D; const float* mg = a.modA + (size_t)mr * NMOD + (a.mode == 1 ? 2 : 5) * D;
-        f32x4 y[8]; float ss = 0.f;
-#pragma unroll
-        for (int j = 0; j < 8; ++j) { const u32x2 yw = *(const u32x2*)(yr + 4 * lane + 256 * j); y[j] = (f32x4){__uint_as_float(yw.x << 16), __uint_as_float(yw.x & 0xffff0000u), __uint_as_float(yw.y << 16), __uint_as_float(yw.y & 0xffff0000u)}; ss += (y[j][0] * y[j][0] + y[j][1] * y[j][1]) + (y[j][2] * y[j][2] + y[j][3] * y[j][3]); }
+        float ss = 0.f;
+#pragma unroll
+        for (int j = 0; j < 8; ++j) ss += (y[j][0] * y[j][0] + y[j][1] * y[j][1]) + (y[j][2] * y[j][2] + y[j][3] * y[j][3]);
         const float rstd = rsqrtf(wave_sum(ss) * (1.f / D) + EPS);
 #pragma unroll
-        for (int j = 0; j < 8; ++j) { const f32x4 g = *(const f32x4*)(a.gA + 4 * lane + 256 * j), mm = *(const f32x4*)(mg + 4 * lane + 256 * j); x[j] = x[j] + mm * (y[j] * rstd * g); }
+        for (int j = 0; j < 8; ++j) { const f32x4 mg = *(const LAS f32x4*)(V0 + 256 * j); x[j] = x[j] + mg * (y[j] * rstd); }
         float* dst = (a.to_out && row < MX) ? a.out + (size_t)row * D : a.X + (size_t)row * D;
         if (!(a.to_out && row >= MX)) {
 #pragma unroll
-            for (int j = 0; j < 8; ++j) *(f32x4*)(dst + 4 * lane + 256 * j) = x[j]; }
+            for (int j = 0; j < 8; ++j) __builtin_nontemporal_store(x[j], (f32x4*)(dst + 4 * lane + 256 * j)); }
     }
     if (a.write_h) {
         float ss = 0.f;
 #pragma unroll
         for (int j = 0; j < 8; ++j) ss += (x[j][0] * x[j][0] + x[j][1] * x[j][1]) + (x[j][2] * x[j][2] + x[j][3] * x[j][3]);
         const float rstd = rsqrtf(wave_sum(ss) * (1.f / D) + EPS);
-        const float* msh = (a.mode == 1 ? a.modA + (size_t)mr * NMOD + 3 * D : a.modB + (size_t)mr * NMOD);
-        const float* msc = msh + D;
         bf16* hr = a.H + (size_t)row * D;
 #pragma unroll
-        for (int j = 0; j < 8; ++j) { const f32x4 g = *(const f32x4*)(a.gB + 4 * lane + 256 * j), sh = *(const f32x4*)(msh + 4 * lane + 256 * j), sc = *(const f32x4*)(msc + 4 * lane + 256 * j);
-            const f32x4 h = (x[j] * rstd * g) * (sc + 1.0f) + sh; u32x2 w; w.x = pk2(h[0], h[1]); w.y = pk2(h[2], h[3]); *(u32x2*)(hr + 4 * lane + 256 * j) = w; }
-    }
+        for (int j = 0; j < 8; ++j) { const f32x4 gs = *(const LAS f32x4*)(V0 + D + 256 * j), sh = *(const LAS f32x4*)(V0 + 2 * D + 256 * j);
+            const f32x4 h = (x[j] * rstd) * gs + sh; u32x2 w; w.x = pk2(h[0], h[1]); w.y = pk2(h[2], h[3]); *(u32x2*)(hr + 4 * lane + 256 * j) = w; }
+    }
+}
+__device__ __forceinline__ void row_pass(const RowArgs& a, int row, int lane, const LAS float* VEC) {
+    const float* xsrc = row_xsrc(a, row);
+    f32x4 x[8], y[8];
+#pragma unroll
+    for (int j = 0; j < 8; ++j) x[j] = __builtin_nontemporal_load((const f32x4*)(xsrc + 4 * lane + 256 * j));
+    if (a.mode != 0) {
+        if (a.YP != nullptr && row >= MX) {
+            const float* yp = a.YP + (size_t)(row - MX) * D + 4 * lane;
+#pragma unroll
+            for (int j = 0; j < 8; ++j) { f32x4 s = *(const f32x4*)(yp + 256 * j);
+#pragma unroll 1
+                for (int k = 1; k < 8; ++k) s += *(const f32x4*)(yp + (size_t)k * MC * D + 256 * j);
+                y[j] = s; }
+        } else {
+            const bf16* yr = a.Y + (size_t)row * D;
+#pragma unroll
+            for (int j = 0; j < 8; ++j) { const u32x2 yw = *(const u32x2*)(yr + 4 * lane + 256 * j); y[j] = (f32x4){__uint_as_float(yw.x << 16), __uint_as_float(yw.x & 0xffff0000u), __uint_as_float(yw.y << 16), __uint_as_float(yw.y & 0xffff0000u)}; }
+        }
+    } else {
+#pragma unroll
+        for (int j = 0; j < 8; ++j) y[j] = (f32x4){0.f, 0.f, 0.f, 0.f};
+    }
+    row_finish(a, row, lane, x, y, VEC);
+}
+__device__ __forceinline__ void row_pass2(const RowArgs& a, int r0, int r1, int lane, const LAS float* VEC) {
+    const float* xs0 = row_xsrc(a, r0); const float* xs1 = row_xsrc(a, r1);
+    f32x4 x0[8], x1[8]; u32x2 w0[8], w1[8];
+#pragma unroll
+    for (int j = 0; j < 8; ++j) { x0[j] = __builtin_nontemporal_load((const f32x4*)(xs0 + 4 * lane + 256 * j)); x1[j] = __builtin_nontemporal_load((const f32x4*)(xs1 + 4 * lane + 256 * j)); }
+    if (a.mode != 0) {
+#pragma unroll
+        for (int j = 0; j < 8; ++j) { w0[j] = __builtin_nontemporal_load((const u32x2*)(a.Y + (size_t)r0 * D + 4 * lane + 256 * j)); w1[j] = __builtin_nontemporal_load((const u32x2*)(a.Y + (size_t)r1 * D + 4 * lane + 256 * j)); }
+    } else {
+#pragma unroll
+        for (int j = 0; j < 8; ++j) { w0[j] = (u32x2){0u, 0u}; w1[j] = (u32x2){0u, 0u}; }
+    }
+    { f32x4 y[8];
+#pragma unroll
+      for (int j = 0; j < 8; ++j) y[j] = (f32x4){__uint_as_float(w0[j].x << 16), __uint_as_float(w0[j].x & 0xffff0000u), __uint_as_float(w0[j].y << 16), __uint_as_float(w0[j].y & 0xffff0000u)};
+      row_finish(a, r0, lane, x0, y, VEC); }
+    { f32x4 y[8];
+#pragma unroll
+      for (int j = 0; j < 8; ++j) y[j] = (f32x4){__uint_as_float(w1[j].x << 16), __uint_as_float(w1[j].x & 0xffff0000u), __uint_as_float(w1[j].y << 16), __uint_as_float(w1[j].y & 0xffff0000u)};
+      row_finish(a, r1, lane, x1, y, VEC); }
+}
+__device__ __forceinline__ void row_phase(const RowArgs& a, int nrows, LAS unsigned char* lds, int tid, int lane, int gw, int ngw) {
+    LAS float* VEC = (LAS float*)lds;
+    row_vectors(a, VEC, tid);
+    __syncthreads();
+    for (int r0 = gw; r0 < nrows; r0 += 2 * ngw) { const int r1 = r0 + ngw;
+        if (r1 < MX) row_pass2(a, r0, r1, lane, VEC);
+        else { row_pass(a, r0, lane, VEC); if (r1 < nrows) row_pass(a, r1, lane, VEC); } }
+    __syncthreads();
 }
 
 __device__ __forceinline__ void gmlp_unit_simple(const bf16* P, bf16* CAT, const float* ln_g, const float* ln_b, const float* ws, const float* bs, int cid, int h, LAS float* vln, int tid) {
@@ -679,14 +761,16 @@
     const float* out_g = a.in[19];
     float* MOD = (float*)(ws + WS_MOD); bf16* WIN = (bf16*)(ws + WS_WIN); bf16* WOUT = (bf16*)(ws + WS_WOUT); bf16* WFI = (bf16*)(ws + WS_WFI); bf16* WFO = (bf16*)(ws + WS_WFO);
     float* X = (float*)(ws + WS_X); bf16* H = (bf16*)(ws + WS_H); bf16* P = (bf16*)(ws + WS_P); bf16* CAT = (bf16*)(ws + WS_CAT); bf16* Y = (bf16*)(ws + WS_Y); bf16* HID = (bf16*)(ws + WS_HID);
-    bf16* DS = (bf16*)(ws + WS_DS); bf16* SP = (bf16*)(ws + WS_SP); float* DEC = (float*)(ws + WS_DEC); bf16* WSB = (bf16*)(ws + WS_WSB); bf16* QKG = (bf16*)(ws + WS_QK);
+    bf16* DS = (bf16*)(ws + WS_DS); bf16* SP = (bf16*)(ws + WS_SP); float* DEC = (float*)(ws + WS_DEC); bf16* WSB = (bf16*)(ws + WS_WSB); bf16* QKG = (bf16*)(ws + WS_QK); float* YP = (float*)(ws + WS_YP);
         const int pb = 2 + 9 * l;
+        constexpr bool LAST = (l == NL - 1);
+        constexpr int NCH_OUT = LAST ? MX / CH : NCHUNK, MROWS = LAST ? MX : M;
         const float* modl = MOD + (size_t)l * 5 * NMOD;
-        if (IN(pb + 0)) REP(1) { pg8::Gemm g{H, WIN + (size_t)l * NP * D, M, NP, D}; pg8::StaticOrder S; S.init(M, NP, G, bid); pg8::EpiProj E{P, NP, 8};
+        if (IN(pb + 0)) REP(1) { pg8::Gemm g{H, WIN + (size_t)l * NP * D, M, NP, D, D}; pg8::StaticOrder S; S.init(M, NP, G, bid); pg8::EpiProj E{P, NP, 8};
             pg8::gemm_phase<pg8::EpiProj, pg8::StaticOrder, true, true>(lds, g, S, E); }
         SEAM(pb + 0);
         if (IN(pb + 1)) REP(2) { PHASE_IDS();
-            for (int u = bid; u < NCHUNK * 8; u += G)
+            for (int u = bid; u < NCH_OUT * 8; u += G)
                 gmlp_unit_fast(P, CAT, ln_g + l * 1024, ln_b + l * 1024, WSB + (size_t)l * 8 * CH * CH, gbs + l * 8 * CH, u >> 3, u & 7, lds, tid, wave);
             for (int u = bid; u < NCHUNK * 8; u += G) { const int dir = u & 1, h = (u >> 1) & 3, cid = u >> 3;
                 gla_g1_unit(P, (dir ? wd2b : wd2f) + l * 16 * 512, (dir ? bdb : bdf) + l * 512, DS, DEC, QKG, cid, h, dir, lds, tid, lane, wave); }
@@ -697,27 +781,31 @@
         }
         SEAM(pb + 2);
         if (IN(pb + 3)) REP(4) { PHASE_IDS();
-            for (int u = bid; u < NCHUNK * 4; u += G)
+            for (int u = bid; u < NCH_OUT * 4; u += G)
                 gla_g3_unit(P, QKG, SP, out_g + l * 1024, CAT, u >> 2, u & 3, lds, tid, lane, wave);
         }
         SEAM(pb + 3);
-        if (IN(pb + 4)) REP(5) { pg8::Gemm g{CAT, WOUT + (size_t)l * D * D, M, D, D}; pg8::StaticOrder S; S.init(M, D, G, bid); pg8::EpiProj E{Y, D, 0};
-            pg8::gemm_phase<pg8::EpiProj, pg8::StaticOrder, true, true>(lds, g, S, E); }
+        if (IN(pb + 4)) REP(5) { { pg8::Gemm g{CAT, WOUT + (size_t)l * D * D, MX, D, D, D}; pg8::StaticOrder S; S.init(MX, D, G, bid); pg8::EpiProj E{Y, D, 0};
+              pg8::gemm_phase<pg8::EpiProj, pg8::StaticOrder, true, true>(lds, g, S, E); }
+            if (!LAST) { pg8::Gemm g{CAT + (size_t)MX * D, WOUT + (size_t)l * D * D, MC, D, D, D}; pg8::SplitOrder S; S.init(MC / 256, D / 256, D / 64, bid); pg8::EpiPartF32 E{YP, D, 0, (size_t)MC * D};
+              pg8::gemm_phase<pg8::EpiPartF32, pg8::SplitOrder, false, true>(lds, g, S, E); } }
         SEAM(pb + 4);
         if (IN(pb + 5)) { PHASE_IDS();
-            RowArgs r{}; r.xin_x = l == 0 ? x : nullptr; r.xin_c = l == 0 ? ctx : nullptr; r.Y = Y; r.X = X; r.H = H; r.modA = modl; r.gA = g_post_mix + l * D; r.gB = g_pre_ffn + l * D; r.mode = 1; r.write_h = 1;
-            for (int row = gw; row < M; row += ngw) row_pass(r, row, lane);
+            RowArgs r{}; r.xin_x = l == 0 ? x : nullptr; r.xin_c = l == 0 ? ctx : nullptr; r.Y = Y; r.YP = LAST ? nullptr : YP; r.X = X; r.H = H; r.modA = modl; r.gA = g_post_mix + l * D; r.gB = g_pre_ffn + l * D; r.mode = 1; r.write_h = 1;
+            row_phase(r, MROWS, lds, tid, lane, gw, ngw);
         }
         SEAM(pb + 5);
-        if (IN(pb + 6)) REP(6) { pg8::Gemm g{H, WFI + (size_t)l * 2 * FF * D, M, 2 * FF, D}; pg8::StaticOrder S; S.init(M, 2 * FF, G, bid); pg8::EpiSwiglu E{HID, FF};
+        if (IN(pb + 6)) REP(6) { pg8::Gemm g{H, WFI + (size_t)l * 2 * FF * D, MROWS, 2 * FF, D, D}; pg8::StaticOrder S; S.init(MROWS, 2 * FF, G, bid); pg8::EpiSwiglu E{HID, FF};
             pg8::gemm_phase<pg8::EpiSwiglu, pg8::StaticOrder, true, true>(lds, g, S, E); }
         SEAM(pb + 6);
-        if (IN(pb + 7)) REP(7) { pg8::Gemm g{HID, WFO + (size_t)l * D * FF, M, D, FF}; pg8::StaticOrder S; S.init(M, D, G, bid); pg8::EpiProj E{Y, D, 0};
-            pg8::gemm_phase<pg8::EpiProj, pg8::StaticOrder, true, true>(lds, g, S, E); }
+        if (IN(pb + 7)) REP(7) { { pg8::Gemm g{HID, WFO + (size_t)l * D * FF, MX, D, FF, FF}; pg8::StaticOrder S; S.init(MX, D, G, bid); pg8::EpiProj E{Y, D, 0};
+              pg8::gemm_phase<pg8::EpiProj, pg8::StaticOrder, true, true>(lds, g, S, E); }
+            if (!LAST) { pg8::Gemm g{HID + (size_t)MX * FF, WFO + (size_t)l * D * FF, MC, D, FF, FF}; pg8::SplitOrder S; S.init(MC / 256, D / 256, FF / 64, bid); pg8::EpiPartF32 E{YP, D, 0, (size_t)MC * D};
+              pg8::gemm_phase<pg8::EpiPartF32, pg8::SplitOrder, false, true>(lds, g, S, E); } }
         SEAM(pb + 7);
         if (IN(pb + 8)) { PHASE_IDS();
-            RowArgs r{}; r.Y = Y; r.X = X; r.out = a.out; r.H = H; r.modA = modl; r.modB = modl + 5 * NMOD; r.gA = g_post_ffn + l * D; r.gB = g_pre_mix + (l + 1 < NL ? l + 1 : l) * D; r.mode = 2; r.write_h = (l + 1 < NL); r.to_out = (l + 1 == NL);
-            for (int row = gw; row < M; row += ngw) row_pass(r, row, lane);
+            RowArgs r{}; r.Y = Y; r.YP = LAST ? nullptr : YP; r.X = X; r.out = a.out; r.H = H; r.modA = modl; r.modB = modl + 5 * NMOD; r.gA = g_post_ffn + l * D; r.gB = g_pre_mix + (l + 1 < NL ? l + 1 : l) * D; r.mode = 2; r.write_h = (l + 1 < NL); r.to_out = (l + 1 == NL);
+            row_phase(r, MROWS, lds, tid, lane, gw, ngw);
         }
         SEAM(pb + 8);
 }
@@ -741,7 +829,7 @@
     const float* out_g = a.in[19]; const float* w_out = a.in[20]; const float* w_fi = a.in[21]; const float* w_fo = a.in[22];
     float* MOD = (float*)(ws + WS_MOD); bf16* WIN = (bf16*)(ws + WS_WIN); bf16* WOUT = (bf16*)(ws + WS_WOUT); bf16* WFI = (bf16*)(ws + WS_WFI); bf16* WFO = (bf16*)(ws + WS_WFO);
     float* X = (float*)(ws + WS_X); bf16* H = (bf16*)(ws + WS_H); bf16* P = (bf16*)(ws + WS_P); bf16* CAT = (bf16*)(ws + WS_CAT); bf16* Y = (bf16*)(ws + WS_Y); bf16* HID = (bf16*)(ws + WS_HID);
-    bf16* DS = (bf16*)(ws + WS_DS); bf16* SP = (bf16*)(ws + WS_SP); float* DEC = (float*)(ws + WS_DEC); bf16* WSB = (bf16*)(ws + WS_WSB); bf16* QKG = (bf16*)(ws + WS_QK);
+    bf16* DS = (bf16*)(ws + WS_DS); bf16* SP = (bf16*)(ws + WS_SP); float* DEC = (float*)(ws + WS_DEC); bf16* WSB = (bf16*)(ws + WS_WSB); bf16* QKG = (bf16*)(ws + WS_QK); float* YP = (float*)(ws + WS_YP);
 
     if (IN(0)) REP(0) { PHASE_IDS();
         LAS float* act = (LAS float*)(lds + 8 * 8448);
@@ -753,7 +841,7 @@
             const float* w = w_mod + ((size_t)l * D + kq) * NMOD + j;
             f32x4 a0 = {0.f, 0.f, 0.f, 0.f}, a1 = a0, a2 = a0, a3 = a0, a4 = a0;
 #pragma unroll 8
-            for (int i = 0; i < D / 8; ++i) { const f32x4 xv = *(const f32x4*)(w + (size_t)(8 * i) * NMOD); const int k = 8 * i + kq;
+            for (int i = 0; i < D / 8; ++i) { const f32x4 xv = __builtin_nontemporal_load((const f32x4*)(w + (size_t)(8 * i) * NMOD)); const int k = 8 * i + kq;
                 a0 += xv * act[0 * D + k]; a1 += xv * act[1 * D + k]; a2 += xv * act[2 * D + k]; a3 += xv * act[3 * D + k]; a4 += xv * act[4 * D + k]; }
 #pragma unroll
             for (int t = 0; t < 4; ++t) {
@@ -774,7 +862,7 @@
     SEAM(0);
     if (IN(1)) { PHASE_IDS();
         RowArgs r{}; r.xin_x = x; r.xin_c = ctx; r.X = X; r.H = H; r.modB = MOD; r.gB = g_pre_mix; r.mode = 0; r.write_h = 1;
-        for (int row = gw; row < M; row += ngw) row_pass(r, row, lane);
+        row_phase(r, M, lds, tid, lane, gw, ngw);
     }
     SEAM(1);
     run_layer<0>(a, lds, bar, tid0, G, bid, lo, hi);
```

After: 7.786 ms. 4.4% less time.
